# Performance work log

Hardware: AMD Instinct MI355X
Metric: run time of the kernel (lower is better)

The kernel has to match this reference:

```python
"""Hybrid decoder trunk: parallel gMLP chunked spatial gating and an RG-LRU recurrence, merged by sigmoid gates, followed by a convolutional gated FFN.

Input  x: (BATCH, SEQ, D_MODEL) float32.
Output  : (BATCH, SEQ, D_MODEL) = final RMSNorm of the residual stream after DEPTH layers.
Each layer:
  h = RMSNorm(x)
  [u | v | x_r | y_r | gA | gB] = h @ W_in            (one combined projection)
  A: y_a = gelu(u) * (tril(W_s) @_chunk LN(gelu(v)) + b_s), with 128-position chunks and 8 head groups
  B: y_b = RG-LRU(causal_conv4(x_r)) * gelu(y_r), with 16 block-diagonal heads
  x += (sigmoid(gA) * (y_a @ P_A) + sigmoid(gB) * (y_b @ P_B)) @ W_out
  x += W_down(gelu(c_g) * c_v), where [c_g | c_v] = causal_conv3(RMSNorm(x) @ W_up)
"""
import jax, jax.numpy as jnp
from jax import lax

D_MODEL = 4096
BATCH = 4
SEQ = 2048
DEPTH = 1

SG_WIDTH = 2048
SG_GROUPS = 8
SG_GROUP_DIM = SG_WIDTH // SG_GROUPS
CHUNK = 128
LRU_WIDTH = 4096
LRU_HEADS = 16
LRU_HEAD_DIM = LRU_WIDTH // LRU_HEADS
LRU_CONV = 4
LRU_C = 8.0
FFN_WIDTH = 3 * D_MODEL
FFN_CONV = 3
EPS = 1e-6
IN_SPLITS = [SG_WIDTH, 2 * SG_WIDTH, 2 * SG_WIDTH + LRU_WIDTH, 2 * SG_WIDTH + 2 * LRU_WIDTH,
             2 * SG_WIDTH + 2 * LRU_WIDTH + D_MODEL]
IN_COLS = 2 * SG_WIDTH + 2 * LRU_WIDTH + 2 * D_MODEL


def rmsnorm(x, g):
    xf = x.astype(jnp.float32)
    var = jnp.mean(xf * xf, axis=-1, keepdims=True)
    return (xf * lax.rsqrt(var + EPS) * g.astype(jnp.float32)).astype(x.dtype)


def layernorm(x, g, b):
    xf = x.astype(jnp.float32)
    mu = jnp.mean(xf, axis=-1, keepdims=True)
    xc = xf - mu
    var = jnp.mean(xc * xc, axis=-1, keepdims=True)
    return (xc * lax.rsqrt(var + EPS) * g.astype(jnp.float32) + b.astype(jnp.float32)).astype(x.dtype)


def causal_dwconv(x, w, b):
    K = w.shape[0]
    S = x.shape[1]
    xp = jnp.pad(x, ((0, 0), (K - 1, 0), (0, 0)))
    w = w.astype(x.dtype)
    out = xp[:, 0:S] * w[0]
    for k in range(1, K):
        out = out + xp[:, k:k + S] * w[k]
    return out + b.astype(x.dtype)


def spatial_gating(u, v, ln_g, ln_b, w_s, b_s):
    B, S, _ = u.shape
    vn = layernorm(v, ln_g, ln_b).reshape(B, S // CHUNK, CHUNK, SG_GROUPS, SG_GROUP_DIM)
    mask = jnp.tril(jnp.ones((CHUNK, CHUNK), dtype=bool))
    w = jnp.where(mask, w_s, 0.0).astype(vn.dtype)
    mixed = jnp.einsum('gts,bcsgd->bctgd', w, vn) + b_s.T.astype(vn.dtype)[:, :, None]
    return u * mixed.reshape(B, S, SG_WIDTH)


def rg_lru(x, w_a, b_a, w_x, b_x, lam):
    B, S, W = x.shape
    xf = x.astype(jnp.float32)
    xh = xf.reshape(B, S, LRU_HEADS, LRU_HEAD_DIM)
    rec_gate = jax.nn.sigmoid(jnp.einsum('bshi,hij->bshj', xh, w_a.astype(jnp.float32)).reshape(B, S, W)
                              + b_a.astype(jnp.float32))
    in_gate = jax.nn.sigmoid(jnp.einsum('bshi,hij->bshj', xh, w_x.astype(jnp.float32)).reshape(B, S, W)
                             + b_x.astype(jnp.float32))
    log_a = -LRU_C * rec_gate * jax.nn.softplus(-lam.astype(jnp.float32))
    a = jnp.exp(log_a)
    gated_x = jnp.sqrt(-jnp.expm1(2.0 * log_a)) * (in_gate * xf)

    def combine(left, right):
        a1, b1 = left
        a2, b2 = right
        return a1 * a2, a2 * b1 + b2

    _, h = lax.associative_scan(combine, (a, gated_x), axis=1)
    return h.astype(x.dtype)


def hybrid_layer(x, g_mix, w_in, sg_ln_g, sg_ln_b, sg_w, sg_b, lru_conv_w, lru_conv_b,
                 lru_wa, lru_ba, lru_wx, lru_bx, lru_lam, p_sg, p_lru, w_out,
                 g_ffn, w_up, ffn_conv_w, ffn_conv_b, w_down):
    h = rmsnorm(x, g_mix)
    proj = h @ w_in.astype(h.dtype)
    z_u, z_v, x_r, y_r, gate_a, gate_b = jnp.split(proj, IN_SPLITS, axis=-1)
    y_a = spatial_gating(jax.nn.gelu(z_u), jax.nn.gelu(z_v), sg_ln_g, sg_ln_b, sg_w, sg_b)
    x_r = causal_dwconv(x_r, lru_conv_w, lru_conv_b)
    y_b = rg_lru(x_r, lru_wa, lru_ba, lru_wx, lru_bx, lru_lam) * jax.nn.gelu(y_r)
    merged = (jax.nn.sigmoid(gate_a) * (y_a @ p_sg.astype(y_a.dtype))
              + jax.nn.sigmoid(gate_b) * (y_b @ p_lru.astype(y_b.dtype)))
    x = x + merged @ w_out.astype(merged.dtype)
    h = rmsnorm(x, g_ffn)
    up = causal_dwconv(h @ w_up.astype(h.dtype), ffn_conv_w, ffn_conv_b)
    c_gate, c_val = jnp.split(up, 2, axis=-1)
    x = x + (jax.nn.gelu(c_gate) * c_val) @ w_down.astype(up.dtype)
    return x


def setup_inputs(seed: int = 0) -> dict:
    key = jax.random.key(seed)
    ks = jax.random.split(key, 24)
    f32 = jnp.float32
    L = DEPTH

    def nrm(k, shape, scale):
        return jax.random.normal(k, shape, f32) * scale

    a0 = jax.random.uniform(ks[14], (L, LRU_WIDTH), f32, 0.9, 0.999)
    p = a0 ** (1.0 / LRU_C)
    lru_lam = jnp.log(p) - jnp.log1p(-p)
    return {
        "x": nrm(ks[0], (BATCH, SEQ, D_MODEL), 1.0),
        "g_mix": 1.0 + nrm(ks[1], (L, D_MODEL), 0.02),
        "w_in": nrm(ks[2], (L, D_MODEL, IN_COLS), D_MODEL ** -0.5),
        "sg_ln_g": 1.0 + nrm(ks[3], (L, SG_WIDTH), 0.02),
        "sg_ln_b": nrm(ks[4], (L, SG_WIDTH), 0.02),
        "sg_w": nrm(ks[5], (L, SG_GROUPS, CHUNK, CHUNK), CHUNK ** -0.5),
        "sg_b": 1.0 + nrm(ks[6], (L, SG_GROUPS, CHUNK), 0.02),
        "lru_conv_w": nrm(ks[7], (L, LRU_CONV, LRU_WIDTH), LRU_CONV ** -0.5),
        "lru_conv_b": nrm(ks[8], (L, LRU_WIDTH), 0.02),
        "lru_wa": nrm(ks[9], (L, LRU_HEADS, LRU_HEAD_DIM, LRU_HEAD_DIM), LRU_HEAD_DIM ** -0.5),
        "lru_ba": nrm(ks[10], (L, LRU_WIDTH), 0.02),
        "lru_wx": nrm(ks[11], (L, LRU_HEADS, LRU_HEAD_DIM, LRU_HEAD_DIM), LRU_HEAD_DIM ** -0.5),
        "lru_bx": nrm(ks[12], (L, LRU_WIDTH), 0.02),
        "lru_lam": lru_lam,
        "p_sg": nrm(ks[15], (L, SG_WIDTH, D_MODEL), SG_WIDTH ** -0.5),
        "p_lru": nrm(ks[16], (L, LRU_WIDTH, D_MODEL), LRU_WIDTH ** -0.5),
        "w_out": nrm(ks[17], (L, D_MODEL, D_MODEL), D_MODEL ** -0.5),
        "g_ffn": 1.0 + nrm(ks[18], (L, D_MODEL), 0.02),
        "w_up": nrm(ks[19], (L, D_MODEL, 2 * FFN_WIDTH), D_MODEL ** -0.5),
        "ffn_conv_w": nrm(ks[20], (L, FFN_CONV, 2 * FFN_WIDTH), FFN_CONV ** -0.5),
        "ffn_conv_b": nrm(ks[21], (L, 2 * FFN_WIDTH), 0.02),
        "w_down": nrm(ks[22], (L, FFN_WIDTH, D_MODEL), FFN_WIDTH ** -0.5),
        "g_final": 1.0 + nrm(ks[23], (D_MODEL,), 0.02),
    }


def reference(x, g_mix, w_in, sg_ln_g, sg_ln_b, sg_w, sg_b, lru_conv_w, lru_conv_b,
              lru_wa, lru_ba, lru_wx, lru_bx, lru_lam, p_sg, p_lru, w_out,
              g_ffn, w_up, ffn_conv_w, ffn_conv_b, w_down, g_final):
    for l in range(DEPTH):
        x = hybrid_layer(x, g_mix[l], w_in[l], sg_ln_g[l], sg_ln_b[l], sg_w[l], sg_b[l],
                         lru_conv_w[l], lru_conv_b[l], lru_wa[l], lru_ba[l], lru_wx[l], lru_bx[l],
                         lru_lam[l], p_sg[l], p_lru[l], w_out[l], g_ffn[l], w_up[l],
                         ffn_conv_w[l], ffn_conv_b[l], w_down[l])
    return rmsnorm(x, g_final)
```

## Files before the change

### kernel.hip

```cpp
#include <hip/hip_runtime.h>
#include <cstdio>
#include <cstdint>

#ifndef MK_N_LAUNCHES
#define MK_N_LAUNCHES 1
#endif

namespace pg8 {
#define PG8_LAS __attribute__((address_space(3)))
typedef unsigned short bf16_t;
typedef short bf16x8 __attribute__((ext_vector_type(8)));
typedef float f32x4 __attribute__((ext_vector_type(4)));
typedef unsigned u32x4 __attribute__((ext_vector_type(4)));
typedef unsigned u32x2 __attribute__((ext_vector_type(2)));
constexpr int BM = 256, BK = 64, HALF = 128, HTB = HALF * BK * 2  , STAGE_BYTES = 8 * HTB, NXCD = 8, WGM = 8;

__host__ __device__ __forceinline__ int lds_byte(int r, int c) { const int st = (r >> 4) * 2 + (c >> 5), rr = r & 15, cc = c & 31, ob = rr * 64 + cc * 2; return st * 1024 + (ob ^ (((ob >> 9) & 1) << 5)); }
__host__ __device__ __forceinline__ void stage_rc(int b, int& R, int& C) { const int st = b / 1024, sb = b % 1024, swz = sb ^ (((sb >> 9) & 1) << 5); R = (st >> 1) * 16 + swz / 64; C = (st & 1) * 32 + (swz % 64) / 2; }
__host__ __device__ __forceinline__ int perm32(int rho) { const int n = rho >> 4, i = rho & 15; return 8 * (i >> 2) + 4 * n + (i & 3); }

struct Unit { int pm, pn; };
struct Gemm { const bf16_t* A; const bf16_t* Bt; int M, N, K; };

struct StaticOrder {
    int nM, nN, nwg, G, c;
    __host__ __device__ void init(int M, int N, int G_, int c_) { nM = M / BM; nN = N / BM; nwg = nM * nN; G = G_; c = c_; }
    __host__ __device__ bool next(int i, Unit& u) const {
        const long L = (long)i * G + c; if (L >= nwg) return false;
        int wgid = (int)L; { const int q = nwg / NXCD, r = nwg % NXCD, xcd = wgid % NXCD, off = wgid / NXCD; wgid = (xcd < r ? xcd * (q + 1) : r * (q + 1) + (xcd - r) * q) + off; }
        const int nig = WGM * nN, gid = wgid / nig, fm = gid * WGM, gsz = (nM - fm) < WGM ? (nM - fm) : WGM;
        u.pm = fm + ((wgid % nig) % gsz); u.pn = (wgid % nig) / gsz; return true;
    }
    __device__ __forceinline__ void a_ready(const Unit&) const {}
    __device__ __forceinline__ void done(const Unit&) const {}
};

__device__ __forceinline__ unsigned cvt_pk_bf16(float lo, float hi) { unsigned r; asm volatile("v_cvt_pk_bf16_f32 %0, %1, %2" : "=v"(r) : "v"(lo), "v"(hi)); return r; }
__device__ __forceinline__ float bf_lo(unsigned w) { return __uint_as_float(w << 16); }
__device__ __forceinline__ float bf_hi(unsigned w) { return __uint_as_float(w & 0xffff0000u); }
__device__ __forceinline__ float sigmoid_f(float z) { return __builtin_amdgcn_rcpf(1.0f + __builtin_amdgcn_exp2f(-1.4426950409f * z)); }
__device__ __forceinline__ float gelu_tanh_f(float v) { const float z = 1.5957691216f * (v + 0.044715f * v * v * v); return v * sigmoid_f(z); }


struct EpiProj {
    static constexpr bool PERM = true, AFTER_DRAIN = false, PERMA = false;
    bf16_t *GU, *GV, *XR, *GYR, *SGA, *SGB; float *vsum, *vsq;
    __device__ __forceinline__ void operator()(const f32x4 (&acc)[2][2][4][2], const Unit& u, int wr, int wc, int fr, int fq) const {
        const int pn = u.pn; bf16_t* base; int ldc, colt, act;
        if (pn < 8)       { base = GU;  ldc = 2048; colt = pn * 256;        act = 1; }
        else if (pn < 16) { base = GV;  ldc = 2048; colt = (pn - 8) * 256;  act = 1; }
        else if (pn < 32) { base = XR;  ldc = 4096; colt = (pn - 16) * 256; act = 0; }
        else if (pn < 48) { base = GYR; ldc = 4096; colt = (pn - 32) * 256; act = 1; }
        else if (pn < 64) { base = SGA; ldc = 4096; colt = (pn - 48) * 256; act = 2; }
        else              { base = SGB; ldc = 4096; colt = (pn - 64) * 256; act = 2; }
        const bool st = (pn >= 8) && (pn < 16);
        const int row0 = u.pm * BM + wr * 64 + fr, col0 = colt + wc * 32 + 8 * fq;
#pragma unroll
        for (int ai = 0; ai < 2; ++ai)
#pragma unroll
            for (int m = 0; m < 4; ++m) { const int row = row0 + ai * HALF + m * 16; bf16_t* rowp = base + (size_t)row * ldc + col0; float s = 0.f, q = 0.f;
#pragma unroll
                for (int bj = 0; bj < 2; ++bj) { f32x4 v0 = acc[ai][bj][m][0], v1 = acc[ai][bj][m][1];
                    if (act == 1) {
#pragma unroll
                        for (int j = 0; j < 4; ++j) { v0[j] = gelu_tanh_f(v0[j]); v1[j] = gelu_tanh_f(v1[j]); } }
                    else if (act == 2) {
#pragma unroll
                        for (int j = 0; j < 4; ++j) { v0[j] = sigmoid_f(v0[j]); v1[j] = sigmoid_f(v1[j]); } }
                    if (st) {
#pragma unroll
                        for (int j = 0; j < 4; ++j) { s += v0[j] + v1[j]; q += v0[j] * v0[j] + v1[j] * v1[j]; } }
                    u32x4 w; w.x = cvt_pk_bf16(v0[0], v0[1]); w.y = cvt_pk_bf16(v0[2], v0[3]); w.z = cvt_pk_bf16(v1[0], v1[1]); w.w = cvt_pk_bf16(v1[2], v1[3]);
                    *(u32x4*)(rowp + bj * HALF) = w; }
                if (st) { s += __shfl_xor(s, 16); s += __shfl_xor(s, 32); q += __shfl_xor(q, 16); q += __shfl_xor(q, 32);
                    if (fq == 0) { unsafeAtomicAdd(vsum + row, s); unsafeAtomicAdd(vsq + row, q); } } }
    }
};
struct EpiPA {
    static constexpr bool PERM = true, AFTER_DRAIN = false, PERMA = false;
    const bf16_t* SG; float* M1;
    __device__ __forceinline__ void operator()(const f32x4 (&acc)[2][2][4][2], const Unit& u, int wr, int wc, int fr, int fq) const {
        const int row0 = u.pm * BM + wr * 64 + fr, col0 = u.pn * BM + wc * 32 + 8 * fq;
#pragma unroll
        for (int ai = 0; ai < 2; ++ai)
#pragma unroll
            for (int m = 0; m < 4; ++m) { const size_t off = (size_t)(row0 + ai * HALF + m * 16) * 4096 + col0;
#pragma unroll
                for (int bj = 0; bj < 2; ++bj) { const u32x4 g = *(const u32x4*)(SG + off + bj * HALF); const f32x4 a0 = acc[ai][bj][m][0], a1 = acc[ai][bj][m][1];
                    f32x4 o0, o1; o0[0] = a0[0] * bf_lo(g.x); o0[1] = a0[1] * bf_hi(g.x); o0[2] = a0[2] * bf_lo(g.y); o0[3] = a0[3] * bf_hi(g.y);
                    o1[0] = a1[0] * bf_lo(g.z); o1[1] = a1[1] * bf_hi(g.z); o1[2] = a1[2] * bf_lo(g.w); o1[3] = a1[3] * bf_hi(g.w);
                    *(f32x4*)(M1 + off + bj * HALF) = o0; *(f32x4*)(M1 + off + bj * HALF + 4) = o1; } }
    }
};
struct EpiPB {
    static constexpr bool PERM = true, AFTER_DRAIN = false, PERMA = false;
    const bf16_t* SG; const float* M1; bf16_t* O;
    __device__ __forceinline__ void operator()(const f32x4 (&acc)[2][2][4][2], const Unit& u, int wr, int wc, int fr, int fq) const {
        const int row0 = u.pm * BM + wr * 64 + fr, col0 = u.pn * BM + wc * 32 + 8 * fq;
#pragma unroll
        for (int ai = 0; ai < 2; ++ai)
#pragma unroll
            for (int m = 0; m < 4; ++m) { const size_t off = (size_t)(row0 + ai * HALF + m * 16) * 4096 + col0;
#pragma unroll
                for (int bj = 0; bj < 2; ++bj) { const u32x4 g = *(const u32x4*)(SG + off + bj * HALF); const f32x4 a0 = acc[ai][bj][m][0], a1 = acc[ai][bj][m][1];
                    const f32x4 p0 = *(const f32x4*)(M1 + off + bj * HALF), p1 = *(const f32x4*)(M1 + off + bj * HALF + 4);
                    u32x4 w; w.x = cvt_pk_bf16(p0[0] + a0[0] * bf_lo(g.x), p0[1] + a0[1] * bf_hi(g.x)); w.y = cvt_pk_bf16(p0[2] + a0[2] * bf_lo(g.y), p0[3] + a0[3] * bf_hi(g.y));
                    w.z = cvt_pk_bf16(p1[0] + a1[0] * bf_lo(g.z), p1[1] + a1[1] * bf_hi(g.z)); w.w = cvt_pk_bf16(p1[2] + a1[2] * bf_lo(g.w), p1[3] + a1[3] * bf_hi(g.w));
                    *(u32x4*)(O + off + bj * HALF) = w; } }
    }
};
template <bool WITH_B> struct EpiResid {
    static constexpr bool PERM = true, AFTER_DRAIN = false, PERMA = false;
    const float* XI; float* XO; bf16_t* XB; const float* gain; float* rowss;
    __device__ __forceinline__ void operator()(const f32x4 (&acc)[2][2][4][2], const Unit& u, int wr, int wc, int fr, int fq) const {
        const int row0 = u.pm * BM + wr * 64 + fr, col0 = u.pn * BM + wc * 32 + 8 * fq;
        f32x4 gv[2][2];
        if (WITH_B) {
#pragma unroll
            for (int bj = 0; bj < 2; ++bj) { gv[bj][0] = *(const f32x4*)(gain + col0 + bj * HALF); gv[bj][1] = *(const f32x4*)(gain + col0 + bj * HALF + 4); } }
#pragma unroll
        for (int ai = 0; ai < 2; ++ai)
#pragma unroll
            for (int m = 0; m < 4; ++m) { const int row = row0 + ai * HALF + m * 16; const size_t off = (size_t)row * 4096 + col0; float q = 0.f;
#pragma unroll
                for (int bj = 0; bj < 2; ++bj) { const f32x4 x0 = *(const f32x4*)(XI + off + bj * HALF) + acc[ai][bj][m][0], x1 = *(const f32x4*)(XI + off + bj * HALF + 4) + acc[ai][bj][m][1];
                    *(f32x4*)(XO + off + bj * HALF) = x0; *(f32x4*)(XO + off + bj * HALF + 4) = x1;
#pragma unroll
                    for (int j = 0; j < 4; ++j) q += x0[j] * x0[j] + x1[j] * x1[j];
                    if (WITH_B) { const f32x4 y0 = x0 * gv[bj][0], y1 = x1 * gv[bj][1]; u32x4 w; w.x = cvt_pk_bf16(y0[0], y0[1]); w.y = cvt_pk_bf16(y0[2], y0[3]); w.z = cvt_pk_bf16(y1[0], y1[1]); w.w = cvt_pk_bf16(y1[2], y1[3]);
                        *(u32x4*)(XB + off + bj * HALF) = w; } }
                q += __shfl_xor(q, 16); q += __shfl_xor(q, 32);
                if (fq == 0) unsafeAtomicAdd(rowss + row, q); }
    }
};
__device__ __forceinline__ float dpp_shr1(float old, float x) { return __int_as_float(__builtin_amdgcn_update_dpp(__float_as_int(old), __float_as_int(x), 0x111, 0xf, 0xf, false)); }
__device__ __forceinline__ float gelu_mul(float g, float v) {
    const float t = g * (-2.3022082f + -0.10294324f * g * g);
    return g * v * __builtin_amdgcn_rcpf(1.0f + __builtin_amdgcn_exp2f(t)); }
struct EpiUpGate {
    static constexpr bool PERM = true, AFTER_DRAIN = false, PERMA = true;
    bf16_t* G; const float* rowss; const float* cw; const float* cb; float* HEAD; float* TAIL; PG8_LAS float* halo;
    __device__ __forceinline__ void operator()(f32x4 (&acc)[2][2][4][2], const Unit& u, int wr, int wc, int fr, int fq) const {
        const int row0 = u.pm * BM + wr * 64 + 4 * fr;
        const int cbase = u.pn * 128 + wc * 32 + 8 * fq;
        f32x4 wg[3], wv[3], bg, bv;
#pragma unroll
        for (int k = 0; k < 3; ++k) { wg[k] = *(const f32x4*)(cw + (size_t)k * 24576 + cbase); wv[k] = *(const f32x4*)(cw + (size_t)k * 24576 + 12288 + cbase); }
        bg = *(const f32x4*)(cb + cbase); bv = *(const f32x4*)(cb + 12288 + cbase);
#pragma unroll
        for (int ai = 0; ai < 2; ++ai) { const f32x4 q = *(const f32x4*)(rowss + row0 + ai * HALF);
#pragma unroll
            for (int m = 0; m < 4; ++m) { const float rs = 1.0f / sqrtf(q[m] * (1.0f / 4096.0f) + 1e-6f);
#pragma unroll
                for (int bj = 0; bj < 2; ++bj) { acc[ai][bj][m][0] *= rs; acc[ai][bj][m][1] *= rs; } } }
        const size_t tb = ((size_t)(u.pm * 96 + u.pn) * 2) * 256;
#pragma unroll
        for (int ai = 0; ai < 2; ++ai) { const int blk = 2 * ai + wr;
            if (fr == 15) {
#pragma unroll
                for (int bj = 0; bj < 2; ++bj)
#pragma unroll
                    for (int n = 0; n < 2; ++n)
#pragma unroll
                        for (int mm = 0; mm < 2; ++mm) { const f32x4 v = acc[ai][bj][2 + mm][n];
#pragma unroll
                            for (int e = 0; e < 4; ++e) halo[((blk * 4 + wc) * 4 + fq) * 32 + (bj * 8 + n * 4 + e) * 2 + mm] = v[e];
                            if (blk == 3) *(f32x4*)(TAIL + tb + (size_t)mm * 256 + bj * HALF + wc * 32 + 8 * fq + 4 * n) = v; } }
            if (blk == 0 && fr == 0) {
#pragma unroll
                for (int bj = 0; bj < 2; ++bj)
#pragma unroll
                    for (int n = 0; n < 2; ++n)
#pragma unroll
                        for (int mm = 0; mm < 2; ++mm) *(f32x4*)(HEAD + tb + (size_t)mm * 256 + bj * HALF + wc * 32 + 8 * fq + 4 * n) = acc[0][bj][mm][n]; } }
        asm volatile("s_waitcnt lgkmcnt(0)" ::: "memory"); __builtin_amdgcn_s_barrier(); asm volatile("" ::: "memory");
#pragma unroll
        for (int n = 0; n < 2; ++n) {
            if (n == 1) {
#pragma unroll
                for (int k = 0; k < 3; ++k) { wg[k] = *(const f32x4*)(cw + (size_t)k * 24576 + cbase + 4); wv[k] = *(const f32x4*)(cw + (size_t)k * 24576 + 12288 + cbase + 4); }
                bg = *(const f32x4*)(cb + cbase + 4); bv = *(const f32x4*)(cb + 12288 + cbase + 4); }
#pragma unroll
            for (int ai = 0; ai < 2; ++ai) { const int blk = 2 * ai + wr; const int pblk = blk > 0 ? blk - 1 : 0; const float hz = blk > 0 ? 1.0f : 0.0f;
                f32x4 q2[2], q3[2];
#pragma unroll
                for (int bj = 0; bj < 2; ++bj) {
                    const PG8_LAS f32x4* hp = (const PG8_LAS f32x4*)(halo + ((pblk * 4 + wc) * 4 + fq) * 32 + (bj * 8 + n * 4) * 2);
                    const f32x4 ha = hp[0] * hz, hb = hp[1] * hz;
                    q2[bj][0] = dpp_shr1(ha[0], acc[ai][bj][2][n][0]); q3[bj][0] = dpp_shr1(ha[1], acc[ai][bj][3][n][0]);
                    q2[bj][1] = dpp_shr1(ha[2], acc[ai][bj][2][n][1]); q3[bj][1] = dpp_shr1(ha[3], acc[ai][bj][3][n][1]);
                    q2[bj][2] = dpp_shr1(hb[0], acc[ai][bj][2][n][2]); q3[bj][2] = dpp_shr1(hb[1], acc[ai][bj][3][n][2]);
                    q2[bj][3] = dpp_shr1(hb[2], acc[ai][bj][2][n][3]); q3[bj][3] = dpp_shr1(hb[3], acc[ai][bj][3][n][3]); }
#pragma unroll
                for (int m = 0; m < 4; ++m) { const int row = row0 + ai * HALF + m;
                    const f32x4 s1g = (m == 0) ? q3[0] : acc[ai][0][m > 0 ? m - 1 : 0][n], s2g = (m == 0) ? q2[0] : (m == 1) ? q3[0] : acc[ai][0][m > 1 ? m - 2 : 0][n];
                    const f32x4 s1v = (m == 0) ? q3[1] : acc[ai][1][m > 0 ? m - 1 : 0][n], s2v = (m == 0) ? q2[1] : (m == 1) ? q3[1] : acc[ai][1][m > 1 ? m - 2 : 0][n];
                    const f32x4 cgt = bg + wg[0] * s2g + wg[1] * s1g + wg[2] * acc[ai][0][m][n], cvl = bv + wv[0] * s2v + wv[1] * s1v + wv[2] * acc[ai][1][m][n];
                    float o[4];
#pragma unroll
                    for (int e = 0; e < 4; ++e) o[e] = gelu_mul(cgt[e], cvl[e]);
                    u32x2 w; w.x = cvt_pk_bf16(o[0], o[1]); w.y = cvt_pk_bf16(o[2], o[3]);
                    *(u32x2*)(G + (size_t)row * 12288 + cbase + 4 * n) = w; } } }
    }
};

template <class Epi, class Sched, bool ALIGN_EPI = false, bool SP2 = false>
__device__ __forceinline__ void gemm_phase(PG8_LAS unsigned char* lds, const Gemm g, const Sched& S, const Epi& E) {
    int tid = threadIdx.x; asm volatile("" : "+v"(tid));
    const int wid = __builtin_amdgcn_readfirstlane(tid >> 6), lane = tid & 63, wr = wid >> 2, wc = wid & 3, fr = lane & 15, fq = lane >> 4;
    const int K = g.K, nt = K / BK;
    unsigned voffA[2], voffB[2];
#pragma unroll
    for (int i = 0; i < 2; ++i) { int R, C; stage_rc(tid * 16 + i * 8192, R, C); const int Rb = Epi::PERM ? ((R & ~31) + perm32(R & 31)) : R;
        const int Ra = Epi::PERMA ? ((R & 64) + 4 * (R & 15) + ((R >> 4) & 3)) : R;
        voffA[i] = (unsigned)(Ra * K + C) * 2u; voffB[i] = (unsigned)(Rb * K + C) * 2u; }
    const size_t kstep = (size_t)(BK * 2);
    const size_t hstep = (size_t)HALF * K * 2;
    const size_t tstep = 2 * hstep;
    const unsigned ldsw = (unsigned)wid * 1024u;
    const int aoff = lds_byte(wr * 64 + fr, fq * 8), boff = lds_byte(wc * 32 + fr, fq * 8);
#define PG8_SA(b, h) (((b) * 2 + (h)) * HTB)
#define PG8_SB(b, h) ((4 + (b) * 2 + (h)) * HTB)
#define PG8_STAGE(bufoff, gbase, voff) do { _Pragma("unroll") for (int _i = 0; _i < 2; ++_i) \
        __builtin_amdgcn_global_load_lds((const unsigned*)((const char*)(gbase) + (voff)[_i]), (PG8_LAS unsigned*)(lds + (bufoff) + ldsw + _i * 8192), 16, 0, 0); } while (0)
#define PG8_LDA(dst, b, h) do { _Pragma("unroll") for (int m = 0; m < 4; ++m) _Pragma("unroll") for (int k = 0; k < 2; ++k) dst[m][k] = *(const PG8_LAS bf16x8*)(lds + PG8_SA(b, h) + aoff + m * 2048 + k * 1024); } while (0)
#define PG8_LDB(dst, b, h) do { _Pragma("unroll") for (int n = 0; n < 2; ++n) _Pragma("unroll") for (int k = 0; k < 2; ++k) dst[n][k] = *(const PG8_LAS bf16x8*)(lds + PG8_SB(b, h) + boff + n * 2048 + k * 1024); } while (0)
#define PG8_MMA(ai, bj, At, Bt) do { __builtin_amdgcn_s_setprio(1); _Pragma("unroll") for (int m = 0; m < 4; ++m) _Pragma("unroll") for (int n = 0; n < 2; ++n) _Pragma("unroll") for (int k = 0; k < 2; ++k) \
        acc[ai][bj][m][n] = __builtin_amdgcn_mfma_f32_16x16x32_bf16(Bt[n][k], At[m][k], acc[ai][bj][m][n], 0, 0, 0); __builtin_amdgcn_s_setprio(0); } while (0)
#define PG8_WAIT_V(n) asm volatile("s_waitcnt vmcnt(" #n ")" ::: "memory")
#define PG8_WAIT_L(n) asm volatile("s_waitcnt lgkmcnt(" #n ")" ::: "memory")
#define PG8_BAR __builtin_amdgcn_s_barrier()
#define PG8_SCHED __builtin_amdgcn_sched_barrier(0)
    Unit cur, nxt; int ui = 0;
    if (!S.next(0, cur)) return;
    f32x4 acc[2][2][4][2];
#pragma unroll
    for (int a = 0; a < 2; ++a)
#pragma unroll
        for (int b = 0; b < 2; ++b)
#pragma unroll
            for (int m = 0; m < 4; ++m)
#pragma unroll
                for (int n = 0; n < 2; ++n) acc[a][b][m][n] = (f32x4){0.f, 0.f, 0.f, 0.f};
    bf16x8 At[4][2], B0[2][2], B1[2][2];
    const char* cA = (const char*)g.A + (size_t)cur.pm * tstep; const char* cB = (const char*)g.Bt + (size_t)cur.pn * tstep;
    S.a_ready(cur);
    if constexpr (SP2) {
        PG8_STAGE(PG8_SB(0, 0), cB, voffB); PG8_STAGE(PG8_SB(0, 1), cB + hstep, voffB); PG8_STAGE(PG8_SA(0, 0), cA, voffA); PG8_STAGE(PG8_SA(0, 1), cA + hstep, voffA);
        if (wr == 1) PG8_BAR;
        PG8_WAIT_V(2); PG8_BAR;
        PG8_STAGE(PG8_SB(1, 0), cB + kstep, voffB); PG8_STAGE(PG8_SA(1, 0), cA + kstep, voffA); PG8_STAGE(PG8_SB(1, 1), cB + hstep + kstep, voffB);
        PG8_WAIT_V(6); PG8_BAR;
    } else {
        PG8_STAGE(PG8_SB(0, 0), cB, voffB); PG8_STAGE(PG8_SA(0, 0), cA, voffA); PG8_STAGE(PG8_SB(0, 1), cB + hstep, voffB); PG8_STAGE(PG8_SA(0, 1), cA + hstep, voffA);
        if (wr == 1) PG8_BAR;
        PG8_WAIT_V(4); PG8_BAR;
        PG8_STAGE(PG8_SB(1, 0), cB + kstep, voffB); PG8_STAGE(PG8_SA(1, 0), cA + kstep, voffA); PG8_STAGE(PG8_SB(1, 1), cB + hstep + kstep, voffB);
        PG8_WAIT_V(6); PG8_BAR;
    }
    for (;;) {
        const bool has_next = S.next(ui + 1, nxt);
        const char* nA = has_next ? (const char*)g.A + (size_t)nxt.pm * tstep : cA; const char* nB = has_next ? (const char*)g.Bt + (size_t)nxt.pn * tstep : cB;
        for (int t = 0; t < nt; t += 2) {
            const bool last = (t == nt - 2);
            const char* a1 = cA + (size_t)(t + 1) * kstep;
            const char* a2 = last ? nA : cA + (size_t)(t + 2) * kstep; const char* b2 = last ? nB : cB + (size_t)(t + 2) * kstep;
            const char* a3 = a2 + kstep; const char* b3 = b2 + kstep;
            if (last && has_next) S.a_ready(nxt);
            if constexpr (SP2) {
            PG8_LDB(B0, 0, 0); PG8_LDB(B1, 0, 1); PG8_SCHED; PG8_LDA(At, 0, 0); PG8_STAGE(PG8_SA(1, 1), a1 + hstep, voffA);
            PG8_WAIT_V(8); PG8_WAIT_L(0); PG8_BAR; PG8_MMA(0, 0, At, B0); PG8_MMA(0, 1, At, B1); PG8_BAR; PG8_SCHED;
            PG8_LDA(At, 0, 1); PG8_STAGE(PG8_SB(0, 0), b2, voffB); PG8_STAGE(PG8_SB(0, 1), b2 + hstep, voffB); PG8_STAGE(PG8_SA(0, 0), a2, voffA);
            PG8_WAIT_V(8); PG8_WAIT_L(0); PG8_BAR; PG8_MMA(1, 0, At, B0); PG8_MMA(1, 1, At, B1); PG8_BAR; PG8_SCHED;
            PG8_LDB(B0, 1, 0); PG8_LDB(B1, 1, 1); PG8_SCHED; PG8_LDA(At, 1, 0); PG8_STAGE(PG8_SA(0, 1), a2 + hstep, voffA);
            PG8_WAIT_V(8); PG8_WAIT_L(0); PG8_BAR; PG8_MMA(0, 0, At, B0); PG8_MMA(0, 1, At, B1); PG8_BAR; PG8_SCHED;
            PG8_LDA(At, 1, 1); PG8_STAGE(PG8_SB(1, 0), b3, voffB); PG8_STAGE(PG8_SB(1, 1), b3 + hstep, voffB); PG8_STAGE(PG8_SA(1, 0), a3, voffA);
            PG8_WAIT_V(8); PG8_WAIT_L(0); PG8_BAR; PG8_MMA(1, 0, At, B0); PG8_MMA(1, 1, At, B1); PG8_BAR; PG8_SCHED;
            } else {
            PG8_LDB(B0, 0, 0); PG8_SCHED; PG8_LDA(At, 0, 0); PG8_STAGE(PG8_SA(1, 1), a1 + hstep, voffA);
            PG8_WAIT_L(8); PG8_BAR; PG8_WAIT_L(0); PG8_MMA(0, 0, At, B0); PG8_BAR; PG8_SCHED;
            PG8_LDB(B1, 0, 1); PG8_STAGE(PG8_SB(0, 0), b2, voffB);
            PG8_BAR; PG8_WAIT_L(0); PG8_MMA(0, 1, At, B1); PG8_BAR;
            PG8_LDA(At, 0, 1); PG8_STAGE(PG8_SA(0, 0), a2, voffA);
            PG8_BAR; PG8_WAIT_L(0); PG8_MMA(1, 0, At, B0); PG8_BAR; PG8_SCHED;
            PG8_STAGE(PG8_SB(0, 1), b2 + hstep, voffB);
            PG8_WAIT_V(6); PG8_BAR; PG8_MMA(1, 1, At, B1); PG8_BAR;
            PG8_LDB(B0, 1, 0); PG8_SCHED; PG8_LDA(At, 1, 0); PG8_STAGE(PG8_SA(0, 1), a2 + hstep, voffA);
            PG8_WAIT_L(8); PG8_BAR; PG8_WAIT_L(0); PG8_MMA(0, 0, At, B0); PG8_BAR; PG8_SCHED;
            PG8_LDB(B1, 1, 1); PG8_STAGE(PG8_SB(1, 0), b3, voffB);
            PG8_BAR; PG8_WAIT_L(0); PG8_MMA(0, 1, At, B1); PG8_BAR;
            PG8_LDA(At, 1, 1); PG8_STAGE(PG8_SA(1, 0), a3, voffA);
            PG8_BAR; PG8_WAIT_L(0); PG8_MMA(1, 0, At, B0); PG8_BAR; PG8_SCHED;
            PG8_STAGE(PG8_SB(1, 1), b3 + hstep, voffB);
            PG8_WAIT_V(6); PG8_BAR; PG8_MMA(1, 1, At, B1); PG8_BAR;
            }
        }
        if constexpr (ALIGN_EPI) { if (wr == 0) PG8_BAR; }
        E(acc, cur, wr, wc, fr, fq); S.done(cur);
        if (!has_next) break;
#pragma unroll
        for (int a = 0; a < 2; ++a)
#pragma unroll
            for (int b = 0; b < 2; ++b)
#pragma unroll
                for (int m = 0; m < 4; ++m)
#pragma unroll
                    for (int n = 0; n < 2; ++n) acc[a][b][m][n] = (f32x4){0.f, 0.f, 0.f, 0.f};
        cur = nxt; cA = nA; cB = nB; ++ui;
        if constexpr (ALIGN_EPI) { if (wr == 1) PG8_BAR; }
    }
    PG8_WAIT_V(0);
    if constexpr (!ALIGN_EPI) { if (wr == 0) PG8_BAR; }
    PG8_BAR;
#undef PG8_SA
#undef PG8_SB
#undef PG8_STAGE
#undef PG8_LDA
#undef PG8_LDB
#undef PG8_MMA
#undef PG8_WAIT_V
#undef PG8_WAIT_L
#undef PG8_BAR
#undef PG8_SCHED
}
}

#ifndef PG8_SP2
#define PG8_SP2 true
#endif
#ifndef PG8_ALIGN
#define PG8_ALIGN true
#endif

constexpr int NWAVES = 8;
constexpr int N_LAUNCHES = MK_N_LAUNCHES;
constexpr int NPH = 9;
constexpr int DM = 4096, SEQ = 2048, NB = 4, M = NB * SEQ;
constexpr int SGW = 2048, SGD = 256, CHUNK = 128;
constexpr int LW = 4096, LH = 16, LHD = 256;
constexpr int FFW = 12288, UPN = 2 * FFW, INC = 20480;
constexpr float EPS = 1e-6f;

constexpr size_t MiB = 1u << 20;
constexpr size_t WS_CTL = 0, CTL_ZERO_BYTES = 1 * MiB;
constexpr size_t WS_WIN = 2 * MiB, WS_WUP = 162 * MiB, WS_WDN = 354 * MiB, WS_PA = 450 * MiB, WS_PB = 466 * MiB, WS_WOUT = 498 * MiB, WS_WA = 530 * MiB, WS_WX = 532 * MiB;
constexpr size_t WS_H = 536 * MiB, WS_GU = 600 * MiB, WS_GV = 632 * MiB, WS_XR = 664 * MiB, WS_GYR = 728 * MiB, WS_SGA = 792 * MiB, WS_SGB = 856 * MiB;
constexpr size_t WS_YA = 920 * MiB, WS_YB = 952 * MiB, WS_M1 = 1016 * MiB, WS_MRG = 1144 * MiB, WS_X1 = 1208 * MiB, WS_X1B = 1336 * MiB, WS_END = 1400 * MiB;
constexpr size_t WS_HEAD = 536 * MiB, WS_TAIL = 544 * MiB;
constexpr size_t WS_G = 920 * MiB;
static_assert(WS_TAIL + (size_t)32 * 96 * 2 * 256 * 4 <= WS_GU && WS_G + (size_t)M * FFW * 2 <= WS_MRG, "overlay map");
constexpr int CW_TMO = 0;
constexpr int CW_BAR = 4096;
constexpr int CW_VSUM = 16384, CW_VSQ = CW_VSUM + M, CW_RSS2 = CW_VSQ + M, CW_RSS3 = CW_RSS2 + M, CW_DUMMY = CW_RSS3 + M;
static_assert((CW_DUMMY + 2 * M) * 4 <= (int)CTL_ZERO_BYTES, "CTL words inside the memset region");

constexpr int LDS_BYTES = 155648;
constexpr int MISC_OFF = 154624;
constexpr int HALO_OFF = 131072;

#define LAS __attribute__((address_space(3)))
typedef unsigned short bf16;
typedef float f32x4 __attribute__((ext_vector_type(4)));
typedef unsigned u32x4 __attribute__((ext_vector_type(4)));
typedef unsigned u32x2 __attribute__((ext_vector_type(2)));
typedef short bf16x8 __attribute__((ext_vector_type(8)));
#define LDS_WAIT() asm volatile("s_waitcnt lgkmcnt(0)" ::: "memory")
#define VM_WAIT() asm volatile("s_waitcnt vmcnt(0)" ::: "memory")
#define LDS_BARRIER() do { asm volatile("s_waitcnt lgkmcnt(0)" ::: "memory"); __builtin_amdgcn_s_barrier(); asm volatile("" ::: "memory"); } while (0)
using pg8::cvt_pk_bf16; using pg8::bf_lo; using pg8::bf_hi; using pg8::sigmoid_f; using pg8::gelu_tanh_f;

#define XB_TMO      128
#define XB_XCNT(j)  (256  + 64 * (j))
#define XB_XSUB(j)  (1280 + 64 * (j))
#define XB_XGEN(j)  (2304 + 64 * (j))
#define XB_TOP      3328
#define XB_TOPGEN   3392
#define XCD_BAR_WORDS 3456
#define XB_SPIN_CAP (1u << 18)
__device__ __forceinline__ unsigned xb_ld(unsigned* p)              { return __hip_atomic_load(p, __ATOMIC_RELAXED, __HIP_MEMORY_SCOPE_AGENT); }
__device__ __forceinline__ unsigned xb_add(unsigned* p, unsigned v) { return __hip_atomic_fetch_add(p, v, __ATOMIC_RELAXED, __HIP_MEMORY_SCOPE_AGENT); }
__device__ __forceinline__ unsigned xb_xcc_id() { return (unsigned)__builtin_amdgcn_s_getreg((3 << 11) | 20) & 0xFu; }
#define XB_SPIN(cond, bar) do { unsigned _sp = 0; while (cond) { __builtin_amdgcn_s_sleep(1); \
    if ((++_sp & 255u) == 0u) { if (xb_ld(&(bar)[XB_TMO])) break; if (_sp > XB_SPIN_CAP) { atomicAdd(&(bar)[XB_TMO], 1u); break; } } } } while (0)
struct XcdBarrier { unsigned* bar; unsigned x; volatile LAS unsigned* st; };
__device__ __forceinline__ XcdBarrier xcd_barrier_post(unsigned* bar, volatile LAS unsigned* st) {
    XcdBarrier b; b.bar = bar; b.x = xb_xcc_id(); b.st = st;
    if (threadIdx.x == 0) (void)xb_add(&bar[XB_XCNT(b.x)], 1u);
    return b;
}
__device__ __forceinline__ void xcd_barrier_complete(unsigned* bar, unsigned x, unsigned& nloc, unsigned& nx) {
    const unsigned G = gridDim.x * gridDim.y * gridDim.z;
    unsigned sum, cnt, mine, sp = 0u;
    for (;;) {
        sum = 0u; cnt = 0u; mine = 0u;
#pragma unroll
        for (unsigned j = 0; j < 16; ++j) { const unsigned c = xb_ld(&bar[XB_XCNT(j)]); sum += c; cnt += (c > 0u) ? 1u : 0u; mine = (j == x) ? c : mine; }
        if (sum == G) break;
        __builtin_amdgcn_s_sleep(1);
        if ((++sp & 255u) == 0u) { if (xb_ld(&bar[XB_TMO])) break; if (sp > XB_SPIN_CAP) { atomicAdd(&bar[XB_TMO], 1u); break; } }
    }
    nloc = mine > 0u ? mine : 1u; nx = cnt > 0u ? cnt : 1u;
}
__device__ __forceinline__ void xcd_barrier(const XcdBarrier& b) {
    asm volatile("s_waitcnt vmcnt(0)" ::: "memory");
    __syncthreads();
    if (threadIdx.x == 0) {
        unsigned* bar = b.bar;
        __builtin_amdgcn_s_waitcnt(0);
        unsigned nloc = b.st[0], nx = b.st[1];
        if (nloc == 0u) { xcd_barrier_complete(bar, b.x, nloc, nx); b.st[0] = nloc; b.st[1] = nx; }
        const unsigned old = xb_add(&bar[XB_XSUB(b.x)], 1u);
        const unsigned gen = old / nloc;
        if (old + 1u == (gen + 1u) * nloc) {
            __builtin_amdgcn_fence(__ATOMIC_RELEASE, "agent");
            asm volatile("s_waitcnt vmcnt(0)" ::: "memory");
            const unsigned og = xb_add(&bar[XB_TOP], 1u);
            const unsigned tg = og / nx;
            if (og + 1u == (tg + 1u) * nx) xb_add(&bar[XB_TOPGEN], 1u);
            else XB_SPIN(xb_ld(&bar[XB_TOPGEN]) == tg, bar);
            __builtin_amdgcn_fence(__ATOMIC_ACQUIRE, "agent");
            xb_add(&bar[XB_XGEN(b.x)], 1u);
            asm volatile("s_waitcnt vmcnt(0)" ::: "memory");
        } else {
            XB_SPIN(xb_ld(&bar[XB_XGEN(b.x)]) == gen, bar);
            __builtin_amdgcn_fence(__ATOMIC_ACQUIRE, "agent");
            asm volatile("s_waitcnt vmcnt(0)" ::: "memory");
        }
    }
    __syncthreads();
}

__device__ __forceinline__ int opaque_tid() { int t = threadIdx.x; asm volatile("" : "+v"(t)); return t; }
__device__ __forceinline__ float wave_sum(float v) {
#pragma unroll
    for (int o = 1; o < 64; o <<= 1) v += __shfl_xor(v, o);
    return v;
}
__device__ __forceinline__ void tr_tile(const float* __restrict__ W, int ldw, bf16* __restrict__ WT, int ldt, int k0, int n0, int dn0, LAS unsigned* scr, int lane) {
    const int nl = (lane & 15) * 4, kq = lane >> 4;
    f32x4 v[16];
#pragma unroll
    for (int i = 0; i < 8; ++i)
#pragma unroll
        for (int h = 0; h < 2; ++h) v[2 * i + h] = *(const f32x4*)(W + (size_t)(k0 + 8 * i + 2 * kq + h) * ldw + n0 + nl);
#pragma unroll
    for (int i = 0; i < 8; ++i)
#pragma unroll
        for (int j = 0; j < 4; ++j) scr[(nl + j) * 33 + 4 * i + kq] = cvt_pk_bf16(v[2 * i][j], v[2 * i + 1][j]);
    LDS_WAIT(); asm volatile("" ::: "memory");
    const int c = lane & 7, nr = lane >> 3;
#pragma unroll
    for (int it = 0; it < 8; ++it) { const int n = 8 * it + nr; const LAS unsigned* s = scr + n * 33 + 4 * c;
        u32x4 o; o.x = s[0]; o.y = s[1]; o.z = s[2]; o.w = s[3];
        *(u32x4*)(WT + (size_t)(dn0 + n) * ldt + k0 + 8 * c) = o; }
    LDS_WAIT(); asm volatile("" ::: "memory");
}

struct Args { const float* in[23]; float* out; unsigned char* ws; int ph_lo, ph_hi; };

__device__ __forceinline__ void p0_prologue(const Args& a, LAS unsigned char* lds, int vcu, int G) {
    const int tid = opaque_tid(), lane = tid & 63, wave = __builtin_amdgcn_readfirstlane(tid >> 6);
    unsigned char* ws = a.ws;
    LAS unsigned* scr = (LAS unsigned*)(lds + wave * 8448);
    const int gw = vcu * NWAVES + wave, NGW = G * NWAVES;
    constexpr int T_IN = (DM / 64) * (INC / 64), T_UP = (DM / 64) * (UPN / 64), T_DN = (FFW / 64) * (DM / 64), T_PA = (SGW / 64) * (DM / 64), T_PB = (LW / 64) * (DM / 64), T_WO = (DM / 64) * (DM / 64), T_G = LH * 16;
    constexpr int NT = T_IN + T_UP + T_DN + T_PA + T_PB + T_WO + 2 * T_G;
    for (int it = gw; it < NT; it += NGW) {
        int r = it;
        if (r < T_IN) { const int nb = INC / 64; tr_tile(a.in[2], INC, (bf16*)(ws + WS_WIN), DM, 64 * (r / nb), 64 * (r % nb), 64 * (r % nb), scr, lane); continue; } r -= T_IN;
        if (r < T_UP) { const int nb = UPN / 64; const int n0 = 64 * (r % nb); const int ch = (n0 < FFW) ? n0 : n0 - FFW; const int dn0 = (ch >> 7) * 256 + (ch & 127) + ((n0 < FFW) ? 0 : 128);
          tr_tile(a.in[18], UPN, (bf16*)(ws + WS_WUP), DM, 64 * (r / nb), n0, dn0, scr, lane); continue; } r -= T_UP;
        if (r < T_DN) { const int nb = DM / 64; tr_tile(a.in[21], DM, (bf16*)(ws + WS_WDN), FFW, 64 * (r / nb), 64 * (r % nb), 64 * (r % nb), scr, lane); continue; } r -= T_DN;
        if (r < T_PA) { const int nb = DM / 64; tr_tile(a.in[14], DM, (bf16*)(ws + WS_PA), SGW, 64 * (r / nb), 64 * (r % nb), 64 * (r % nb), scr, lane); continue; } r -= T_PA;
        if (r < T_PB) { const int nb = DM / 64; tr_tile(a.in[15], DM, (bf16*)(ws + WS_PB), LW, 64 * (r / nb), 64 * (r % nb), 64 * (r % nb), scr, lane); continue; } r -= T_PB;
        if (r < T_WO) { const int nb = DM / 64; tr_tile(a.in[16], DM, (bf16*)(ws + WS_WOUT), DM, 64 * (r / nb), 64 * (r % nb), 64 * (r % nb), scr, lane); continue; } r -= T_WO;
        if (r < T_G) { const int hd = r >> 4, t = r & 15; tr_tile(a.in[9] + (size_t)hd * LHD * LHD, LHD, (bf16*)(ws + WS_WA) + (size_t)hd * LHD * LHD, LHD, 64 * (t >> 2), 64 * (t & 3), 64 * (t & 3), scr, lane); continue; } r -= T_G;
        { const int hd = r >> 4, t = r & 15; tr_tile(a.in[11] + (size_t)hd * LHD * LHD, LHD, (bf16*)(ws + WS_WX) + (size_t)hd * LHD * LHD, LHD, 64 * (t >> 2), 64 * (t & 3), 64 * (t & 3), scr, lane); }
    }
    const float* x = a.in[0]; const f32x4* gm = (const f32x4*)a.in[1] + lane; bf16* H = (bf16*)(ws + WS_H);
    for (int m = gw; m < M; m += NGW) {
        const f32x4* xr = (const f32x4*)(x + (size_t)m * DM) + lane; f32x4 v[16]; float s = 0.f;
#pragma unroll
        for (int j = 0; j < 16; ++j) { v[j] = xr[64 * j]; s += (v[j][0] * v[j][0] + v[j][1] * v[j][1]) + (v[j][2] * v[j][2] + v[j][3] * v[j][3]); }
        const float rs = 1.0f / sqrtf(wave_sum(s) * (1.0f / DM) + EPS);
        u32x2* o = (u32x2*)(H + (size_t)m * DM) + lane;
#pragma unroll
        for (int j = 0; j < 16; ++j) { const f32x4 g = gm[64 * j]; u32x2 w; w.x = cvt_pk_bf16(v[j][0] * rs * g[0], v[j][1] * rs * g[1]); w.y = cvt_pk_bf16(v[j][2] * rs * g[2], v[j][3] * rs * g[3]); o[64 * j] = w; }
    }
}

constexpr int MA_PITCH = 272;
constexpr int MA_WT = 0, MA_VN = 128 * MA_PITCH;
__device__ __forceinline__ void mixer_a_unit(const Args& a, LAS unsigned char* lds, int unit) {
    const int tid = opaque_tid(), lane = tid & 63, wave = __builtin_amdgcn_readfirstlane(tid >> 6);
    unsigned char* ws = a.ws;
    const int g = unit & 7, bc = unit >> 3;
    const int R0 = bc * CHUNK, C0 = g * SGD;
    const bf16* GU = (const bf16*)(ws + WS_GU); const bf16* GV = (const bf16*)(ws + WS_GV); bf16* YA = (bf16*)(ws + WS_YA);
    const float* vsum = (const float*)(ws + WS_CTL) + CW_VSUM; const float* vsq = (const float*)(ws + WS_CTL) + CW_VSQ;
    { const int t = tid >> 2, sq = tid & 3; const float* src = a.in[5] + ((size_t)g * CHUNK + t) * CHUNK + 32 * sq;
#pragma unroll
      for (int i = 0; i < 4; ++i) { const f32x4 w0 = *(const f32x4*)(src + 8 * i), w1 = *(const f32x4*)(src + 8 * i + 4); const int s0 = 32 * sq + 8 * i;
          float e[8] = {w0[0], w0[1], w0[2], w0[3], w1[0], w1[1], w1[2], w1[3]};
#pragma unroll
          for (int j = 0; j < 8; ++j) e[j] = (s0 + j <= t) ? e[j] : 0.f;
          u32x4 o; o.x = cvt_pk_bf16(e[0], e[1]); o.y = cvt_pk_bf16(e[2], e[3]); o.z = cvt_pk_bf16(e[4], e[5]); o.w = cvt_pk_bf16(e[6], e[7]);
          *(LAS u32x4*)(lds + MA_WT + t * MA_PITCH + s0 * 2) = o; } }
    { const int s0 = 2 * lane; const int r0 = R0 + s0;
      const float mu0 = vsum[r0] * (1.0f / SGW), mu1 = vsum[r0 + 1] * (1.0f / SGW);
      const float rs0 = 1.0f / sqrtf(fmaxf(vsq[r0] * (1.0f / SGW) - mu0 * mu0, 0.f) + EPS), rs1 = 1.0f / sqrtf(fmaxf(vsq[r0 + 1] * (1.0f / SGW) - mu1 * mu1, 0.f) + EPS);
#pragma unroll
      for (int it = 0; it < 4; ++it) { const int cg = wave * 4 + it; const int col = C0 + 8 * cg;
          const u32x4 q0 = *(const u32x4*)(GV + (size_t)r0 * SGW + col), q1 = *(const u32x4*)(GV + (size_t)(r0 + 1) * SGW + col);
          const f32x4 lg0 = *(const f32x4*)(a.in[3] + col), lg1 = *(const f32x4*)(a.in[3] + col + 4), lb0 = *(const f32x4*)(a.in[4] + col), lb1 = *(const f32x4*)(a.in[4] + col + 4);
          const float x0[8] = {bf_lo(q0.x), bf_hi(q0.x), bf_lo(q0.y), bf_hi(q0.y), bf_lo(q0.z), bf_hi(q0.z), bf_lo(q0.w), bf_hi(q0.w)};
          const float x1[8] = {bf_lo(q1.x), bf_hi(q1.x), bf_lo(q1.y), bf_hi(q1.y), bf_lo(q1.z), bf_hi(q1.z), bf_lo(q1.w), bf_hi(q1.w)};
          const float lg[8] = {lg0[0], lg0[1], lg0[2], lg0[3], lg1[0], lg1[1], lg1[2], lg1[3]}, lb[8] = {lb0[0], lb0[1], lb0[2], lb0[3], lb1[0], lb1[1], lb1[2], lb1[3]};
#pragma unroll
          for (int j = 0; j < 8; ++j) { const float n0 = (x0[j] - mu0) * rs0 * lg[j] + lb[j], n1 = (x1[j] - mu1) * rs1 * lg[j] + lb[j];
              *(LAS unsigned*)(lds + MA_VN + (8 * cg + j) * MA_PITCH + 4 * lane) = cvt_pk_bf16(n0, n1); } } }
    LDS_WAIT(); __syncthreads();
    const int fr = lane & 15, fq = lane >> 4;
    f32x4 acc[8][2];
#pragma unroll
    for (int m = 0; m < 8; ++m) { acc[m][0] = (f32x4){0.f, 0.f, 0.f, 0.f}; acc[m][1] = (f32x4){0.f, 0.f, 0.f, 0.f}; }
#pragma unroll
    for (int ks = 0; ks < 4; ++ks) {
        bf16x8 vf[2];
#pragma unroll
        for (int n = 0; n < 2; ++n) vf[n] = *(const LAS bf16x8*)(lds + MA_VN + (32 * wave + 16 * n + fr) * MA_PITCH + (32 * ks + 8 * fq) * 2);
#pragma unroll
        for (int m = 0; m < 8; ++m) { if (32 * ks > 16 * m + 15) continue;
            const bf16x8 wf = *(const LAS bf16x8*)(lds + MA_WT + (16 * m + fr) * MA_PITCH + (32 * ks + 8 * fq) * 2);
#pragma unroll
            for (int n = 0; n < 2; ++n) acc[m][n] = __builtin_amdgcn_mfma_f32_16x16x32_bf16(vf[n], wf, acc[m][n], 0, 0, 0); }
    }
#pragma unroll
    for (int m = 0; m < 8; ++m) { const int t = 16 * m + fr; const float bs = a.in[6][g * CHUNK + t];
#pragma unroll
        for (int n = 0; n < 2; ++n) { const size_t off = (size_t)(R0 + t) * SGW + C0 + 32 * wave + 16 * n + 4 * fq; const u32x2 gu = *(const u32x2*)(GU + off);
            u32x2 o; o.x = cvt_pk_bf16(bf_lo(gu.x) * (acc[m][n][0] + bs), bf_hi(gu.x) * (acc[m][n][1] + bs)); o.y = cvt_pk_bf16(bf_lo(gu.y) * (acc[m][n][2] + bs), bf_hi(gu.y) * (acc[m][n][3] + bs));
            *(u32x2*)(YA + off) = o; } }
    __syncthreads();
}

constexpr int MB_XPITCH = 528;
constexpr int MB_XC = 0, MB_AG = 128 * MB_XPITCH  , MB_CTAB = MB_AG + 128 * 65 * 8  ;
static_assert(MB_CTAB + 5 * 256 * 4 <= MISC_OFF, "mixer B LDS map");
typedef float f32x2 __attribute__((ext_vector_type(2)));
__device__ __forceinline__ void mixer_b_unit(const Args& a, LAS unsigned char* lds, int unit) {
    const int tid = opaque_tid(), lane = tid & 63, wave = __builtin_amdgcn_readfirstlane(tid >> 6);
    unsigned char* ws = a.ws;
    const int q = unit & 3, hd = (unit >> 2) & 15, b = unit >> 6;
    const int HC = hd * LHD, OC = HC + 64 * q;
    const bf16* XR = (const bf16*)(ws + WS_XR); const bf16* GYR = (const bf16*)(ws + WS_GYR); bf16* YB = (bf16*)(ws + WS_YB);
    const bf16* WaT = (const bf16*)(ws + WS_WA) + (size_t)hd * LHD * LHD; const bf16* WxT = (const bf16*)(ws + WS_WX) + (size_t)hd * LHD * LHD;
    const int fr = lane & 15, fq = lane >> 4, cb = wave & 3, rh = wave >> 2;
    bf16x8 bfa[8], bfx[8];
#pragma unroll
    for (int ks = 0; ks < 8; ++ks) { const size_t o = (size_t)(64 * q + 16 * cb + fr) * LHD + 32 * ks + 8 * fq; bfa[ks] = *(const bf16x8*)(WaT + o); bfx[ks] = *(const bf16x8*)(WxT + o); }
    float ba[4], bx[4], sp[4];
#pragma unroll
    for (int e = 0; e < 4; ++e) { const int col = OC + 16 * cb + 4 * fq + e; ba[e] = a.in[10][col]; bx[e] = a.in[12][col]; sp[e] = -8.0f * log1pf(expf(-a.in[13][col])); }
    const int cg = tid & 31, rg = tid >> 5;
    LAS float* ctab = (LAS float*)(lds + MB_CTAB);
    for (int i = tid; i < 5 * LHD; i += NWAVES * 64) { const int k = i >> 8, c = i & 255; ctab[i] = (k < 4) ? a.in[7][(size_t)k * LW + HC + c] : a.in[8][HC + c]; }
    LAS f32x2* ag = (LAS f32x2*)(lds + MB_AG);
    const int c8 = lane & 7, rgp = lane >> 3;
    float carry = 0.f;
    const bf16* xrp = XR + ((size_t)b * SEQ + 8 * rg) * LW + HC + 8 * cg;
    u32x4 raw[11];
#pragma unroll
    for (int i = 0; i < 11; ++i) raw[i] = (8 * rg - 3 + i >= 0) ? *(const u32x4*)(xrp + (ptrdiff_t)(i - 3) * LW) : (u32x4){0u, 0u, 0u, 0u};
    LDS_WAIT(); __syncthreads();
    for (int step = 0; step < SEQ / 128; ++step) {
        const int t0 = step * 128; const size_t rowbase = (size_t)b * SEQ + t0;
        { f32x4 cw[5][2];
#pragma unroll
          for (int k = 0; k < 5; ++k) { cw[k][0] = *(const LAS f32x4*)(ctab + k * LHD + 8 * cg); cw[k][1] = *(const LAS f32x4*)(ctab + k * LHD + 8 * cg + 4); }
#pragma unroll
          for (int r = 0; r < 8; ++r) { float o[8];
#pragma unroll
              for (int j = 0; j < 8; ++j) o[j] = cw[4][j >> 2][j & 3];
#pragma unroll
              for (int k = 0; k < 4; ++k) { const u32x4 w = raw[r + k];
                  o[0] += cw[k][0][0] * bf_lo(w.x); o[1] += cw[k][0][1] * bf_hi(w.x); o[2] += cw[k][0][2] * bf_lo(w.y); o[3] += cw[k][0][3] * bf_hi(w.y);
                  o[4] += cw[k][1][0] * bf_lo(w.z); o[5] += cw[k][1][1] * bf_hi(w.z); o[6] += cw[k][1][2] * bf_lo(w.w); o[7] += cw[k][1][3] * bf_hi(w.w); }
              u32x4 p; p.x = cvt_pk_bf16(o[0], o[1]); p.y = cvt_pk_bf16(o[2], o[3]); p.z = cvt_pk_bf16(o[4], o[5]); p.w = cvt_pk_bf16(o[6], o[7]);
              *(LAS u32x4*)(lds + MB_XC + (8 * rg + r) * MB_XPITCH + 16 * cg) = p; } }
        if (step + 1 < SEQ / 128) {
#pragma unroll
            for (int i = 0; i < 11; ++i) raw[i] = *(const u32x4*)(xrp + (ptrdiff_t)(t0 + 128 + i - 3) * LW); }
        const size_t gb = (rowbase + 16 * rgp) * LW + OC + 8 * wave + c8;
        unsigned short yr[16];
#pragma unroll
        for (int i = 0; i < 16; ++i) yr[i] = GYR[gb + (size_t)i * LW];
        LDS_BARRIER();
        { f32x4 ca[4], cx[4];
#pragma unroll
          for (int m = 0; m < 4; ++m) { ca[m] = (f32x4){0.f, 0.f, 0.f, 0.f}; cx[m] = (f32x4){0.f, 0.f, 0.f, 0.f}; }
#pragma unroll
          for (int ks = 0; ks < 8; ++ks)
#pragma unroll
              for (int m = 0; m < 4; ++m) { const bf16x8 af = *(const LAS bf16x8*)(lds + MB_XC + (64 * rh + 16 * m + fr) * MB_XPITCH + (32 * ks + 8 * fq) * 2);
                  ca[m] = __builtin_amdgcn_mfma_f32_16x16x32_bf16(bfa[ks], af, ca[m], 0, 0, 0); cx[m] = __builtin_amdgcn_mfma_f32_16x16x32_bf16(bfx[ks], af, cx[m], 0, 0, 0); }
#pragma unroll
          for (int m = 0; m < 4; ++m) { const int r = 64 * rh + 16 * m + fr; const int cl = 16 * cb + 4 * fq;
              const u32x2 xw = *(const LAS u32x2*)(lds + MB_XC + r * MB_XPITCH + (64 * q + cl) * 2);
              const float xv[4] = {bf_lo(xw.x), bf_hi(xw.x), bf_lo(xw.y), bf_hi(xw.y)};
#pragma unroll
              for (int e = 0; e < 4; ++e) { const float rgt = sigmoid_f(ca[m][e] + ba[e]), ig = sigmoid_f(cx[m][e] + bx[e]);
                  const float la = rgt * sp[e]; const float av = __builtin_amdgcn_exp2f(1.4426950409f * la);
                  const float y = 2.0f * la;
                  const float om = (y > -0.0625f) ? -y * (1.0f + y * (0.5f + y * (0.16666667f + y * 0.041666668f))) : (1.0f - av * av);
                  ag[r * 65 + cl + e] = (f32x2){av, __builtin_amdgcn_sqrtf(om) * ig * xv[e]}; } } }
        LDS_BARRIER();
        { f32x2 v[16]; float P = 1.f, Hh = 0.f;
#pragma unroll
          for (int i = 0; i < 16; ++i) { v[i] = ag[(16 * rgp + i) * 65 + 8 * wave + c8]; Hh = v[i].x * Hh + v[i].y; P *= v[i].x; }
#pragma unroll
          for (int d = 8; d < 64; d <<= 1) { const float Pp = __shfl_up(P, d), Hp = __shfl_up(Hh, d); if (lane >= d) { Hh = P * Hp + Hh; P = P * Pp; } }
          const float Pe = __shfl_up(P, 8), He = __shfl_up(Hh, 8);
          float c = (rgp == 0) ? carry : (Pe * carry + He);
          const float Pt = __shfl(P, 56 + c8), Ht = __shfl(Hh, 56 + c8);
          carry = Pt * carry + Ht;
#pragma unroll
          for (int i = 0; i < 16; ++i) { c = v[i].x * c + v[i].y; const float y = c * __uint_as_float((unsigned)yr[i] << 16); YB[gb + (size_t)i * LW] = (bf16)(cvt_pk_bf16(y, 0.f) & 0xffffu); } }
    }
    __syncthreads();
}

__device__ __forceinline__ void p6_fixup(const Args& a, int vcu, int G) {
    const int gt = vcu * (NWAVES * 64) + opaque_tid(), NT = G * NWAVES * 64;
    unsigned char* ws = a.ws; const float* HEAD = (const float*)(ws + WS_HEAD); const float* TAIL = (const float*)(ws + WS_TAIL); bf16* Gb = (bf16*)(ws + WS_G);
    const float* cw = a.in[19]; const float* cbv = a.in[20];
    for (int item = gt; item < 32 * 96 * 128; item += NT) {
        const int jj = item & 127, t = item >> 7, pn = t % 96, pm = t / 96; const int c = 128 * pn + jj;
        const float* hb = HEAD + ((size_t)(pm * 96 + pn) * 2) * 256;
        const float h0g = hb[jj], h1g = hb[256 + jj], h0v = hb[128 + jj], h1v = hb[256 + 128 + jj];
        float t0g = 0.f, t1g = 0.f, t0v = 0.f, t1v = 0.f;
        if (pm & 7) { const float* tb = TAIL + ((size_t)((pm - 1) * 96 + pn) * 2) * 256; t0g = tb[jj]; t1g = tb[256 + jj]; t0v = tb[128 + jj]; t1v = tb[256 + 128 + jj]; }
        const float wg0 = cw[c], wg1 = cw[UPN + c], wg2 = cw[2 * UPN + c], wv0 = cw[FFW + c], wv1 = cw[UPN + FFW + c], wv2 = cw[2 * UPN + FFW + c], bg = cbv[c], bv = cbv[FFW + c];
        const float g0 = bg + wg0 * t0g + wg1 * t1g + wg2 * h0g, v0 = bv + wv0 * t0v + wv1 * t1v + wv2 * h0v;
        const float g1 = bg + wg0 * t1g + wg1 * h0g + wg2 * h1g, v1 = bv + wv0 * t1v + wv1 * h0v + wv2 * h1v;
        Gb[(size_t)(256 * pm) * FFW + c] = (bf16)(cvt_pk_bf16(gelu_tanh_f(g0) * v0, 0.f) & 0xffffu);
        Gb[(size_t)(256 * pm + 1) * FFW + c] = (bf16)(cvt_pk_bf16(gelu_tanh_f(g1) * v1, 0.f) & 0xffffu);
    }
}

__device__ __forceinline__ void p8_final(const Args& a, int vcu, int G) {
    const int tid = opaque_tid(), lane = tid & 63, gw = vcu * NWAVES + __builtin_amdgcn_readfirstlane(tid >> 6), NGW = G * NWAVES;
    const float* rss = (const float*)(a.ws + WS_CTL) + CW_RSS3; const f32x4* gf = (const f32x4*)a.in[22] + lane;
    for (int m = gw; m < M; m += NGW) { const float rs = 1.0f / sqrtf(rss[m] * (1.0f / DM) + EPS); f32x4* o = (f32x4*)(a.out + (size_t)m * DM) + lane;
#pragma unroll
        for (int j = 0; j < 16; ++j) { const f32x4 v = o[64 * j], g = gf[64 * j]; o[64 * j] = v * rs * g; } }
}

__global__ void __launch_bounds__(NWAVES * 64, 2) hyb_fwd(Args args) {
    extern __shared__ __attribute__((aligned(16))) unsigned char lds_raw[];
    LAS unsigned char* lds = (LAS unsigned char*)lds_raw;
    volatile LAS unsigned* MISC = (volatile LAS unsigned*)(lds + MISC_OFF);
    const int tid = threadIdx.x;
    const int G = gridDim.x; const int bx = blockIdx.x; const int vcu = (G % 8 == 0) ? (bx % 8) * (G / 8) + bx / 8 : bx;
    unsigned char* ws = args.ws;
    unsigned* ctl = (unsigned*)(ws + WS_CTL);
    for (int u = tid; u < (LDS_BYTES - MISC_OFF) / 4; u += NWAVES * 64) ((LAS unsigned*)(lds + MISC_OFF))[u] = 0u;
    __syncthreads();
    XcdBarrier bar; bar.bar = ctl + CW_BAR; bar.x = 0; bar.st = nullptr;
    if (N_LAUNCHES == 1) bar = xcd_barrier_post(ctl + CW_BAR, MISC + 8);
#define GRID_BAR() do { if (N_LAUNCHES == 1) xcd_barrier(bar); } while (0)
    const int lo = args.ph_lo, hi = args.ph_hi;
#ifndef PH_MASK
#define PH_MASK 0x1ff
#endif
#ifndef REP_PH
#define REP_PH -1
#endif
#define NREP(k) ((REP_PH == (k)) ? 2 : 1)
#define IN(k) (((PH_MASK >> (k)) & 1) && lo <= (k) && (k) < hi)
#define BOTH(k) (IN(k) && IN((k) + 1))
    float* fctl = (float*)ctl;

    if (IN(0)) { for (int rep = 0; rep < NREP(0); ++rep) p0_prologue(args, lds, vcu, G); if (BOTH(0)) GRID_BAR(); }

    if (IN(1)) {
        pg8::Gemm g{(const bf16*)(ws + WS_H), (const bf16*)(ws + WS_WIN), M, INC, DM}; pg8::StaticOrder S; S.init(M, INC, G, bx);
        pg8::EpiProj E{(bf16*)(ws + WS_GU), (bf16*)(ws + WS_GV), (bf16*)(ws + WS_XR), (bf16*)(ws + WS_GYR), (bf16*)(ws + WS_SGA), (bf16*)(ws + WS_SGB), fctl + CW_VSUM, fctl + CW_VSQ};
        pg8::gemm_phase<pg8::EpiProj, pg8::StaticOrder, PG8_ALIGN, PG8_SP2>(lds, g, S, E);
        if (NREP(1) == 2) { pg8::EpiProj E2 = E; E2.vsum = fctl + CW_DUMMY; E2.vsq = fctl + CW_DUMMY + M; pg8::gemm_phase<pg8::EpiProj, pg8::StaticOrder, PG8_ALIGN, PG8_SP2>(lds, g, S, E2); }
        if (BOTH(1)) GRID_BAR();
    }

    if (IN(2)) {
        for (int rep = 0; rep < NREP(20); ++rep) for (int u = bx; u < NB * LH * 4; u += G) mixer_b_unit(args, lds, u);
        for (int rep = 0; rep < NREP(21); ++rep) for (int u = bx; u < NB * (SEQ / CHUNK) * 8; u += G) mixer_a_unit(args, lds, u);
        if (BOTH(2)) GRID_BAR();
    }

    if (IN(3)) {
        { pg8::Gemm g{(const bf16*)(ws + WS_YA), (const bf16*)(ws + WS_PA), M, DM, SGW}; pg8::StaticOrder S; S.init(M, DM, G, bx);
          pg8::EpiPA E{(const bf16*)(ws + WS_SGA), (float*)(ws + WS_M1)};
          pg8::gemm_phase<pg8::EpiPA, pg8::StaticOrder, PG8_ALIGN, PG8_SP2>(lds, g, S, E); }
        { pg8::Gemm g{(const bf16*)(ws + WS_YB), (const bf16*)(ws + WS_PB), M, DM, LW}; pg8::StaticOrder S; S.init(M, DM, G, bx);
          pg8::EpiPB E{(const bf16*)(ws + WS_SGB), (const float*)(ws + WS_M1), (bf16*)(ws + WS_MRG)};
          pg8::gemm_phase<pg8::EpiPB, pg8::StaticOrder, PG8_ALIGN, PG8_SP2>(lds, g, S, E); }
        if (NREP(3) == 2) {
        { pg8::Gemm g{(const bf16*)(ws + WS_YA), (const bf16*)(ws + WS_PA), M, DM, SGW}; pg8::StaticOrder S; S.init(M, DM, G, bx);
          pg8::EpiPA E{(const bf16*)(ws + WS_SGA), (float*)(ws + WS_M1)};
          pg8::gemm_phase<pg8::EpiPA, pg8::StaticOrder, PG8_ALIGN, PG8_SP2>(lds, g, S, E); }
        { pg8::Gemm g{(const bf16*)(ws + WS_YB), (const bf16*)(ws + WS_PB), M, DM, LW}; pg8::StaticOrder S; S.init(M, DM, G, bx);
          pg8::EpiPB E{(const bf16*)(ws + WS_SGB), (const float*)(ws + WS_M1), (bf16*)(ws + WS_MRG)};
          pg8::gemm_phase<pg8::EpiPB, pg8::StaticOrder, PG8_ALIGN, PG8_SP2>(lds, g, S, E); }
        }
        if (BOTH(3)) GRID_BAR();
    }

    if (IN(4)) {
        pg8::Gemm g{(const bf16*)(ws + WS_MRG), (const bf16*)(ws + WS_WOUT), M, DM, DM}; pg8::StaticOrder S; S.init(M, DM, G, bx);
        pg8::EpiResid<true> E{args.in[0], (float*)(ws + WS_X1), (bf16*)(ws + WS_X1B), args.in[17], fctl + CW_RSS2};
        pg8::gemm_phase<pg8::EpiResid<true>, pg8::StaticOrder, PG8_ALIGN, PG8_SP2>(lds, g, S, E);
        if (NREP(4) == 2) { pg8::EpiResid<true> E2 = E; E2.rowss = fctl + CW_DUMMY; pg8::gemm_phase<pg8::EpiResid<true>, pg8::StaticOrder, PG8_ALIGN, PG8_SP2>(lds, g, S, E2); }
        if (BOTH(4)) GRID_BAR();
    }

    if (IN(5)) {
        pg8::Gemm g{(const bf16*)(ws + WS_X1B), (const bf16*)(ws + WS_WUP), M, UPN, DM}; pg8::StaticOrder S; S.init(M, UPN, G, bx);
        pg8::EpiUpGate E{(bf16*)(ws + WS_G), fctl + CW_RSS2, args.in[19], args.in[20], (float*)(ws + WS_HEAD), (float*)(ws + WS_TAIL), (LAS float*)(lds + HALO_OFF)};
        pg8::gemm_phase<pg8::EpiUpGate, pg8::StaticOrder, PG8_ALIGN, PG8_SP2>(lds, g, S, E);
        if (NREP(5) == 2) pg8::gemm_phase<pg8::EpiUpGate, pg8::StaticOrder, PG8_ALIGN, PG8_SP2>(lds, g, S, E);
        if (BOTH(5)) GRID_BAR();
    }

    if (IN(6)) { for (int rep = 0; rep < NREP(6); ++rep) p6_fixup(args, vcu, G); if (BOTH(6)) GRID_BAR(); }

    if (IN(7)) {
        pg8::Gemm g{(const bf16*)(ws + WS_G), (const bf16*)(ws + WS_WDN), M, DM, FFW}; pg8::StaticOrder S; S.init(M, DM, G, bx);
        pg8::EpiResid<false> E{(const float*)(ws + WS_X1), args.out, nullptr, nullptr, fctl + CW_RSS3};
        pg8::gemm_phase<pg8::EpiResid<false>, pg8::StaticOrder, PG8_ALIGN, PG8_SP2>(lds, g, S, E);
        if (NREP(7) == 2) { pg8::EpiResid<false> E2 = E; E2.rowss = fctl + CW_DUMMY; pg8::gemm_phase<pg8::EpiResid<false>, pg8::StaticOrder, PG8_ALIGN, PG8_SP2>(lds, g, S, E2); }
        if (BOTH(7)) GRID_BAR();
    }

    if (IN(8)) p8_final(args, vcu, G);
#undef IN
#undef BOTH
#undef GRID_BAR
}

extern "C" void kernel_launch(void* const* d_in, const int* in_sizes, int n_in, void* d_out, int out_size, void* d_ws, size_t ws_size, hipStream_t stream) {
    static int grid = 0;
    if (grid == 0) {
        if (n_in != 23 || out_size != M * DM || ws_size < WS_END) { fprintf(stderr, "kernel_launch: unexpected shapes (n_in %d, out %d, ws %zu)\n", n_in, out_size, ws_size); grid = -1; return; }
        int dev = 0, cus = 0, per_cu = 0;
        if (hipGetDevice(&dev) != hipSuccess || hipDeviceGetAttribute(&cus, hipDeviceAttributeMultiprocessorCount, dev) != hipSuccess) { grid = -1; return; }
        if (hipFuncSetAttribute((const void*)hyb_fwd, hipFuncAttributeMaxDynamicSharedMemorySize, LDS_BYTES) != hipSuccess) { fprintf(stderr, "kernel_launch: hipFuncSetAttribute failed\n"); grid = -1; return; }
        if (hipOccupancyMaxActiveBlocksPerMultiprocessor(&per_cu, (const void*)hyb_fwd, NWAVES * 64, LDS_BYTES) != hipSuccess || per_cu < 1) { fprintf(stderr, "kernel_launch: occupancy query says %d\n", per_cu); }
        (void)hipGetLastError();
        grid = cus;
    }
    if (grid < 0) return;
    (void)in_sizes;
    (void)hipMemsetAsync((char*)d_ws + WS_CTL, 0, CTL_ZERO_BYTES, stream);
    Args a{};
    for (int i = 0; i < 23; ++i) a.in[i] = (const float*)d_in[i];
    a.out = (float*)d_out; a.ws = (unsigned char*)d_ws;
    if (N_LAUNCHES == 1) { a.ph_lo = 0; a.ph_hi = NPH; hipLaunchKernelGGL(hyb_fwd, dim3(grid), dim3(NWAVES * 64), LDS_BYTES, stream, a); }
    else for (int p = 0; p < NPH; ++p) { a.ph_lo = p; a.ph_hi = p + 1; hipLaunchKernelGGL(hyb_fwd, dim3(grid), dim3(NWAVES * 64), LDS_BYTES, stream, a); }
}
```

Baseline: 4.247 ms.

## Fuse P_A and P_B projections into one dual-K GEMM and slim residual epilogues

The two gate-weighted projections are merged into a single GEMM pass. Accumulators from the P_A K-loop are rescaled by sigmoid(gA)/sigmoid(gB) in the middle, the P_B loop continues into the same registers, and the epilogue multiplies by sigmoid(gB). This removes the fp32 M1 intermediate round trip and one GEMM epilogue. The g_ffn gain is folded into W_up during the in-kernel weight transpose. The mid-layer residual is now kept only as bf16 (X1B) instead of fp32, and the epilogue loads are software-prefetched. The trade-off is extra precision risk from the ratio trick (denominator clamped to 1e-20) and from bf16 residual storage.

```diff
diff --git a/kernel.hip b/kernel.hip
--- a/kernel.hip
+++ b/kernel.hip
@@ -76,61 +76,90 @@
                     if (fq == 0) { unsafeAtomicAdd(vsum + row, s); unsafeAtomicAdd(vsq + row, q); } } }
     }
 };
-struct EpiPA {
+struct EpiMerge {
     static constexpr bool PERM = true, AFTER_DRAIN = false, PERMA = false;
-    const bf16_t* SG; float* M1;
+    const bf16_t* SGA; const bf16_t* SGB; bf16_t* O;
+    __device__ __forceinline__ void mid(f32x4 (&acc)[2][2][4][2], const Unit& u, int wr, int wc, int fr, int fq) const {
+        asm volatile("" : "+v"(fr), "+v"(fq));
+        const int row0 = u.pm * BM + wr * 64 + fr, col0 = u.pn * BM + wc * 32 + 8 * fq;
+#pragma unroll
+        for (int ai = 0; ai < 2; ++ai)
+#pragma unroll
+            for (int m = 0; m < 4; ++m) { const size_t off = (size_t)(row0 + ai * HALF + m * 16) * 4096 + col0;
+#pragma unroll
+                for (int bj = 0; bj < 2; ++bj) { const u32x4 ga = *(const u32x4*)(SGA + off + bj * HALF), gb = *(const u32x4*)(SGB + off + bj * HALF);
+                    const unsigned wa[4] = {ga.x, ga.y, ga.z, ga.w}, wb[4] = {gb.x, gb.y, gb.z, gb.w};
+#pragma unroll
+                    for (int p = 0; p < 4; ++p) { const float rl = bf_lo(wa[p]) * __builtin_amdgcn_rcpf(fmaxf(bf_lo(wb[p]), 1e-20f)), rh = bf_hi(wa[p]) * __builtin_amdgcn_rcpf(fmaxf(bf_hi(wb[p]), 1e-20f));
+                        acc[ai][bj][m][p >> 1][(p & 1) * 2] *= rl; acc[ai][bj][m][p >> 1][(p & 1) * 2 + 1] *= rh; } }
+                if (m == 3) asm volatile("" : "+v"(acc[ai][0][0][0]), "+v"(acc[ai][0][0][1]), "+v"(acc[ai][1][0][0]), "+v"(acc[ai][1][0][1]), "+v"(acc[ai][0][1][0]), "+v"(acc[ai][0][1][1]), "+v"(acc[ai][1][1][0]), "+v"(acc[ai][1][1][1]), "+v"(acc[ai][0][2][0]), "+v"(acc[ai][0][2][1]), "+v"(acc[ai][1][2][0]), "+v"(acc[ai][1][2][1]), "+v"(acc[ai][0][3][0]), "+v"(acc[ai][0][3][1]), "+v"(acc[ai][1][3][0]), "+v"(acc[ai][1][3][1]) :: "memory"); }
+    }
     __device__ __forceinline__ void operator()(const f32x4 (&acc)[2][2][4][2], const Unit& u, int wr, int wc, int fr, int fq) const {
         const int row0 = u.pm * BM + wr * 64 + fr, col0 = u.pn * BM + wc * 32 + 8 * fq;
-#pragma unroll
-        for (int ai = 0; ai < 2; ++ai)
-#pragma unroll
-            for (int m = 0; m < 4; ++m) { const size_t off = (size_t)(row0 + ai * HALF + m * 16) * 4096 + col0;
-#pragma unroll
-                for (int bj = 0; bj < 2; ++bj) { const u32x4 g = *(const u32x4*)(SG + off + bj * HALF); const f32x4 a0 = acc[ai][bj][m][0], a1 = acc[ai][bj][m][1];
-                    f32x4 o0, o1; o0[0] = a0[0] * bf_lo(g.x); o0[1] = a0[1] * bf_hi(g.x); o0[2] = a0[2] * bf_lo(g.y); o0[3] = a0[3] * bf_hi(g.y);
-                    o1[0] = a1[0] * bf_lo(g.z); o1[1] = a1[1] * bf_hi(g.z); o1[2] = a1[2] * bf_lo(g.w); o1[3] = a1[3] * bf_hi(g.w);
-                    *(f32x4*)(M1 + off + bj * HALF) = o0; *(f32x4*)(M1 + off + bj * HALF + 4) = o1; } }
+        const bf16_t* gp = SGB + (size_t)row0 * 4096 + col0;
+        u32x4 gin[3][2];
+#define EPI_LOAD(g) do { const bf16_t* p_ = gp + (size_t)(((g) >> 2) * HALF + ((g) & 3) * 16) * 4096; gin[(g) % 3][0] = *(const u32x4*)(p_); gin[(g) % 3][1] = *(const u32x4*)(p_ + HALF); } while (0)
+        EPI_LOAD(0); EPI_LOAD(1);
+#pragma unroll
+        for (int gi = 0; gi < 8; ++gi) { const int ai = gi >> 2, m = gi & 3;
+            if (gi + 2 < 8) EPI_LOAD(gi + 2);
+            const size_t off = (size_t)(row0 + ai * HALF + m * 16) * 4096 + col0;
+#pragma unroll
+            for (int bj = 0; bj < 2; ++bj) { const u32x4 g = gin[gi % 3][bj]; const f32x4 a0 = acc[ai][bj][m][0], a1 = acc[ai][bj][m][1];
+                u32x4 w; w.x = cvt_pk_bf16(a0[0] * fmaxf(bf_lo(g.x), 1e-20f), a0[1] * fmaxf(bf_hi(g.x), 1e-20f)); w.y = cvt_pk_bf16(a0[2] * fmaxf(bf_lo(g.y), 1e-20f), a0[3] * fmaxf(bf_hi(g.y), 1e-20f));
+                w.z = cvt_pk_bf16(a1[0] * fmaxf(bf_lo(g.z), 1e-20f), a1[1] * fmaxf(bf_hi(g.z), 1e-20f)); w.w = cvt_pk_bf16(a1[2] * fmaxf(bf_lo(g.w), 1e-20f), a1[3] * fmaxf(bf_hi(g.w), 1e-20f));
+                *(u32x4*)(O + off + bj * HALF) = w; } }
+#undef EPI_LOAD
     }
 };
-struct EpiPB {
+struct EpiOut {
     static constexpr bool PERM = true, AFTER_DRAIN = false, PERMA = false;
-    const bf16_t* SG; const float* M1; bf16_t* O;
+    const float* XI; bf16_t* XB; float* rowss;
     __device__ __forceinline__ void operator()(const f32x4 (&acc)[2][2][4][2], const Unit& u, int wr, int wc, int fr, int fq) const {
         const int row0 = u.pm * BM + wr * 64 + fr, col0 = u.pn * BM + wc * 32 + 8 * fq;
-#pragma unroll
-        for (int ai = 0; ai < 2; ++ai)
-#pragma unroll
-            for (int m = 0; m < 4; ++m) { const size_t off = (size_t)(row0 + ai * HALF + m * 16) * 4096 + col0;
-#pragma unroll
-                for (int bj = 0; bj < 2; ++bj) { const u32x4 g = *(const u32x4*)(SG + off + bj * HALF); const f32x4 a0 = acc[ai][bj][m][0], a1 = acc[ai][bj][m][1];
-                    const f32x4 p0 = *(const f32x4*)(M1 + off + bj * HALF), p1 = *(const f32x4*)(M1 + off + bj * HALF + 4);
-                    u32x4 w; w.x = cvt_pk_bf16(p0[0] + a0[0] * bf_lo(g.x), p0[1] + a0[1] * bf_hi(g.x)); w.y = cvt_pk_bf16(p0[2] + a0[2] * bf_lo(g.y), p0[3] + a0[3] * bf_hi(g.y));
-                    w.z = cvt_pk_bf16(p1[0] + a1[0] * bf_lo(g.z), p1[1] + a1[1] * bf_hi(g.z)); w.w = cvt_pk_bf16(p1[2] + a1[2] * bf_lo(g.w), p1[3] + a1[3] * bf_hi(g.w));
-                    *(u32x4*)(O + off + bj * HALF) = w; } }
+        const float* xp = XI + (size_t)row0 * 4096 + col0;
+        f32x4 xin[3][4];
+#define EPI_LOAD(g) do { const float* p_ = xp + (size_t)(((g) >> 2) * HALF + ((g) & 3) * 16) * 4096; \
+            xin[(g) % 3][0] = *(const f32x4*)(p_); xin[(g) % 3][1] = *(const f32x4*)(p_ + 4); xin[(g) % 3][2] = *(const f32x4*)(p_ + HALF); xin[(g) % 3][3] = *(const f32x4*)(p_ + HALF + 4); } while (0)
+        EPI_LOAD(0); EPI_LOAD(1);
+#pragma unroll
+        for (int g = 0; g < 8; ++g) { const int ai = g >> 2, m = g & 3;
+            if (g + 2 < 8) EPI_LOAD(g + 2);
+            const int row = row0 + ai * HALF + m * 16; const size_t off = (size_t)row * 4096 + col0; float q = 0.f;
+#pragma unroll
+            for (int bj = 0; bj < 2; ++bj) { const f32x4 x0 = xin[g % 3][2 * bj] + acc[ai][bj][m][0], x1 = xin[g % 3][2 * bj + 1] + acc[ai][bj][m][1];
+#pragma unroll
+                for (int j = 0; j < 4; ++j) q += x0[j] * x0[j] + x1[j] * x1[j];
+                u32x4 w; w.x = cvt_pk_bf16(x0[0], x0[1]); w.y = cvt_pk_bf16(x0[2], x0[3]); w.z = cvt_pk_bf16(x1[0], x1[1]); w.w = cvt_pk_bf16(x1[2], x1[3]);
+                *(u32x4*)(XB + off + bj * HALF) = w; }
+            q += __shfl_xor(q, 16); q += __shfl_xor(q, 32);
+            if (fq == 0) unsafeAtomicAdd(rowss + row, q); }
+#undef EPI_LOAD
     }
 };
-template <bool WITH_B> struct EpiResid {
+struct EpiDown {
     static constexpr bool PERM = true, AFTER_DRAIN = false, PERMA = false;
-    const float* XI; float* XO; bf16_t* XB; const float* gain; float* rowss;
+    const bf16_t* XI; float* XO; float* rowss;
     __device__ __forceinline__ void operator()(const f32x4 (&acc)[2][2][4][2], const Unit& u, int wr, int wc, int fr, int fq) const {
         const int row0 = u.pm * BM + wr * 64 + fr, col0 = u.pn * BM + wc * 32 + 8 * fq;
-        f32x4 gv[2][2];
-        if (WITH_B) {
-#pragma unroll
-            for (int bj = 0; bj < 2; ++bj) { gv[bj][0] = *(const f32x4*)(gain + col0 + bj * HALF); gv[bj][1] = *(const f32x4*)(gain + col0 + bj * HALF + 4); } }
-#pragma unroll
-        for (int ai = 0; ai < 2; ++ai)
-#pragma unroll
-            for (int m = 0; m < 4; ++m) { const int row = row0 + ai * HALF + m * 16; const size_t off = (size_t)row * 4096 + col0; float q = 0.f;
-#pragma unroll
-                for (int bj = 0; bj < 2; ++bj) { const f32x4 x0 = *(const f32x4*)(XI + off + bj * HALF) + acc[ai][bj][m][0], x1 = *(const f32x4*)(XI + off + bj * HALF + 4) + acc[ai][bj][m][1];
-                    *(f32x4*)(XO + off + bj * HALF) = x0; *(f32x4*)(XO + off + bj * HALF + 4) = x1;
-#pragma unroll
-                    for (int j = 0; j < 4; ++j) q += x0[j] * x0[j] + x1[j] * x1[j];
-                    if (WITH_B) { const f32x4 y0 = x0 * gv[bj][0], y1 = x1 * gv[bj][1]; u32x4 w; w.x = cvt_pk_bf16(y0[0], y0[1]); w.y = cvt_pk_bf16(y0[2], y0[3]); w.z = cvt_pk_bf16(y1[0], y1[1]); w.w = cvt_pk_bf16(y1[2], y1[3]);
-                        *(u32x4*)(XB + off + bj * HALF) = w; } }
-                q += __shfl_xor(q, 16); q += __shfl_xor(q, 32);
-                if (fq == 0) unsafeAtomicAdd(rowss + row, q); }
+        const bf16_t* xp = XI + (size_t)row0 * 4096 + col0;
+        u32x4 xin[3][2];
+#define EPI_LOAD(g) do { const bf16_t* p_ = xp + (size_t)(((g) >> 2) * HALF + ((g) & 3) * 16) * 4096; xin[(g) % 3][0] = *(const u32x4*)(p_); xin[(g) % 3][1] = *(const u32x4*)(p_ + HALF); } while (0)
+        EPI_LOAD(0); EPI_LOAD(1);
+#pragma unroll
+        for (int g = 0; g < 8; ++g) { const int ai = g >> 2, m = g & 3;
+            if (g + 2 < 8) EPI_LOAD(g + 2);
+            const int row = row0 + ai * HALF + m * 16; const size_t off = (size_t)row * 4096 + col0; float q = 0.f;
+#pragma unroll
+            for (int bj = 0; bj < 2; ++bj) { const u32x4 r = xin[g % 3][bj]; const f32x4 a0 = acc[ai][bj][m][0], a1 = acc[ai][bj][m][1];
+                f32x4 x0, x1; x0[0] = bf_lo(r.x) + a0[0]; x0[1] = bf_hi(r.x) + a0[1]; x0[2] = bf_lo(r.y) + a0[2]; x0[3] = bf_hi(r.y) + a0[3];
+                x1[0] = bf_lo(r.z) + a1[0]; x1[1] = bf_hi(r.z) + a1[1]; x1[2] = bf_lo(r.w) + a1[2]; x1[3] = bf_hi(r.w) + a1[3];
+                *(f32x4*)(XO + off + bj * HALF) = x0; *(f32x4*)(XO + off + bj * HALF + 4) = x1;
+#pragma unroll
+                for (int j = 0; j < 4; ++j) q += x0[j] * x0[j] + x1[j] * x1[j]; }
+            q += __shfl_xor(q, 16); q += __shfl_xor(q, 32);
+            if (fq == 0) unsafeAtomicAdd(rowss + row, q); }
+#undef EPI_LOAD
     }
 };
 __device__ __forceinline__ float dpp_shr1(float old, float x) { return __int_as_float(__builtin_amdgcn_update_dpp(__float_as_int(old), __float_as_int(x), 0x111, 0xf, 0xf, false)); }
@@ -323,7 +352,101 @@
 #undef PG8_BAR
 #undef PG8_SCHED
 }
-}
+template <class Epi, class Sched>
+__device__ __forceinline__ void gemm_phase_dual(PG8_LAS unsigned char* lds, const Gemm g  , const bf16_t* A0, const bf16_t* Bt0, int K0, const Sched& S, const Epi& E) {
+    int tid = threadIdx.x; asm volatile("" : "+v"(tid));
+    const int wid = __builtin_amdgcn_readfirstlane(tid >> 6), lane = tid & 63, wr = wid >> 2, wc = wid & 3, fr = lane & 15, fq = lane >> 4;
+    const int K = g.K;
+    unsigned voffA[2], voffB[2];
+#pragma unroll
+    for (int i = 0; i < 2; ++i) { int R, C; stage_rc(tid * 16 + i * 8192, R, C); const int Rb = Epi::PERM ? ((R & ~31) + perm32(R & 31)) : R;
+        voffA[i] = (unsigned)(R * K + C) * 2u; voffB[i] = (unsigned)(Rb * K + C) * 2u; }
+    const size_t kstep = (size_t)(BK * 2);
+    const size_t hstep = (size_t)HALF * K * 2;
+    const size_t tstep = 2 * hstep;
+    const unsigned ldsw = (unsigned)wid * 1024u;
+    const int aoff = lds_byte(wr * 64 + fr, fq * 8), boff = lds_byte(wc * 32 + fr, fq * 8);
+#define PG8_SA(b, h) (((b) * 2 + (h)) * HTB)
+#define PG8_SB(b, h) ((4 + (b) * 2 + (h)) * HTB)
+#define PG8_STAGE(bufoff, gbase, voff) do { _Pragma("unroll") for (int _i = 0; _i < 2; ++_i) \
+        __builtin_amdgcn_global_load_lds((const unsigned*)((const char*)(gbase) + (voff)[_i]), (PG8_LAS unsigned*)(lds + (bufoff) + ldsw + _i * 8192), 16, 0, 0); } while (0)
+#define PG8_LDA(dst, b, h) do { _Pragma("unroll") for (int m = 0; m < 4; ++m) _Pragma("unroll") for (int k = 0; k < 2; ++k) dst[m][k] = *(const PG8_LAS bf16x8*)(lds + PG8_SA(b, h) + aoff + m * 2048 + k * 1024); } while (0)
+#define PG8_LDB(dst, b, h) do { _Pragma("unroll") for (int n = 0; n < 2; ++n) _Pragma("unroll") for (int k = 0; k < 2; ++k) dst[n][k] = *(const PG8_LAS bf16x8*)(lds + PG8_SB(b, h) + boff + n * 2048 + k * 1024); } while (0)
+#define PG8_MMA(ai, bj, At, Bt) do { __builtin_amdgcn_s_setprio(1); _Pragma("unroll") for (int m = 0; m < 4; ++m) _Pragma("unroll") for (int n = 0; n < 2; ++n) _Pragma("unroll") for (int k = 0; k < 2; ++k) \
+        acc[ai][bj][m][n] = __builtin_amdgcn_mfma_f32_16x16x32_bf16(Bt[n][k], At[m][k], acc[ai][bj][m][n], 0, 0, 0); __builtin_amdgcn_s_setprio(0); } while (0)
+#define PG8_WAIT_V(n) asm volatile("s_waitcnt vmcnt(" #n ")" ::: "memory")
+#define PG8_WAIT_L(n) asm volatile("s_waitcnt lgkmcnt(" #n ")" ::: "memory")
+#define PG8_BAR __builtin_amdgcn_s_barrier()
+#define PG8_SCHED __builtin_amdgcn_sched_barrier(0)
+    Unit cur, nxt; int ui = 0;
+    if (!S.next(0, cur)) return;
+    f32x4 acc[2][2][4][2];
+#pragma unroll
+    for (int a = 0; a < 2; ++a)
+#pragma unroll
+        for (int b = 0; b < 2; ++b)
+#pragma unroll
+            for (int m = 0; m < 4; ++m)
+#pragma unroll
+                for (int n = 0; n < 2; ++n) acc[a][b][m][n] = (f32x4){0.f, 0.f, 0.f, 0.f};
+    bf16x8 At[4][2], B0[2][2], B1[2][2];
+    const char* cA = (const char*)A0 + (size_t)cur.pm * tstep; const char* cB = (const char*)Bt0 + (size_t)cur.pn * tstep;
+    PG8_STAGE(PG8_SB(0, 0), cB, voffB); PG8_STAGE(PG8_SB(0, 1), cB + hstep, voffB); PG8_STAGE(PG8_SA(0, 0), cA, voffA); PG8_STAGE(PG8_SA(0, 1), cA + hstep, voffA);
+    if (wr == 1) PG8_BAR;
+    PG8_WAIT_V(2); PG8_BAR;
+    PG8_STAGE(PG8_SB(1, 0), cB + kstep, voffB); PG8_STAGE(PG8_SA(1, 0), cA + kstep, voffA); PG8_STAGE(PG8_SB(1, 1), cB + hstep + kstep, voffB);
+    PG8_WAIT_V(6); PG8_BAR;
+#define PG8_KLOOP(NT, CA, CB, NA, NB) for (int t = 0; t < (NT); t += 2) { \
+            const bool last = (t == (NT) - 2); \
+            const char* a1 = (CA) + (size_t)(t + 1) * kstep; \
+            const char* a2 = last ? (NA) : (CA) + (size_t)(t + 2) * kstep; const char* b2 = last ? (NB) : (CB) + (size_t)(t + 2) * kstep; \
+            const char* a3 = a2 + kstep; const char* b3 = b2 + kstep; \
+            PG8_LDB(B0, 0, 0); PG8_LDB(B1, 0, 1); PG8_SCHED; PG8_LDA(At, 0, 0); PG8_STAGE(PG8_SA(1, 1), a1 + hstep, voffA); \
+            PG8_WAIT_V(8); PG8_WAIT_L(0); PG8_BAR; PG8_MMA(0, 0, At, B0); PG8_MMA(0, 1, At, B1); PG8_BAR; PG8_SCHED; \
+            PG8_LDA(At, 0, 1); PG8_STAGE(PG8_SB(0, 0), b2, voffB); PG8_STAGE(PG8_SB(0, 1), b2 + hstep, voffB); PG8_STAGE(PG8_SA(0, 0), a2, voffA); \
+            PG8_WAIT_V(8); PG8_WAIT_L(0); PG8_BAR; PG8_MMA(1, 0, At, B0); PG8_MMA(1, 1, At, B1); PG8_BAR; PG8_SCHED; \
+            PG8_LDB(B0, 1, 0); PG8_LDB(B1, 1, 1); PG8_SCHED; PG8_LDA(At, 1, 0); PG8_STAGE(PG8_SA(0, 1), a2 + hstep, voffA); \
+            PG8_WAIT_V(8); PG8_WAIT_L(0); PG8_BAR; PG8_MMA(0, 0, At, B0); PG8_MMA(0, 1, At, B1); PG8_BAR; PG8_SCHED; \
+            PG8_LDA(At, 1, 1); PG8_STAGE(PG8_SB(1, 0), b3, voffB); PG8_STAGE(PG8_SB(1, 1), b3 + hstep, voffB); PG8_STAGE(PG8_SA(1, 0), a3, voffA); \
+            PG8_WAIT_V(8); PG8_WAIT_L(0); PG8_BAR; PG8_MMA(1, 0, At, B0); PG8_MMA(1, 1, At, B1); PG8_BAR; PG8_SCHED; }
+    const int nt0 = K0 / BK, nt1 = K / BK;
+    for (;;) {
+        const char* mA = (const char*)g.A + (size_t)cur.pm * tstep; const char* mB = (const char*)g.Bt + (size_t)cur.pn * tstep;
+        PG8_KLOOP(nt0, cA, cB, mA, mB)
+        E.mid(acc, cur, wr, wc, fr, fq);
+        const bool has_next = S.next(ui + 1, nxt);
+        const char* nA = has_next ? (const char*)A0 + (size_t)nxt.pm * tstep : mA; const char* nB = has_next ? (const char*)Bt0 + (size_t)nxt.pn * tstep : mB;
+        PG8_KLOOP(nt1, mA, mB, nA, nB)
+        if (wr == 0) PG8_BAR;
+        E(acc, cur, wr, wc, fr, fq);
+        if (!has_next) break;
+#pragma unroll
+        for (int a = 0; a < 2; ++a)
+#pragma unroll
+            for (int b = 0; b < 2; ++b)
+#pragma unroll
+                for (int m = 0; m < 4; ++m)
+#pragma unroll
+                    for (int n = 0; n < 2; ++n) acc[a][b][m][n] = (f32x4){0.f, 0.f, 0.f, 0.f};
+        cur = nxt; cA = nA; cB = nB; ++ui;
+        if (wr == 1) PG8_BAR;
+    }
+#undef PG8_KLOOP
+    PG8_WAIT_V(0);
+    PG8_BAR;
+#undef PG8_SA
+#undef PG8_SB
+#undef PG8_STAGE
+#undef PG8_LDA
+#undef PG8_LDB
+#undef PG8_MMA
+#undef PG8_WAIT_V
+#undef PG8_WAIT_L
+#undef PG8_BAR
+#undef PG8_SCHED
+}
+}
+
 
 #ifndef PG8_SP2
 #define PG8_SP2 true
@@ -343,12 +466,12 @@
 
 constexpr size_t MiB = 1u << 20;
 constexpr size_t WS_CTL = 0, CTL_ZERO_BYTES = 1 * MiB;
-constexpr size_t WS_WIN = 2 * MiB, WS_WUP = 162 * MiB, WS_WDN = 354 * MiB, WS_PA = 450 * MiB, WS_PB = 466 * MiB, WS_WOUT = 498 * MiB, WS_WA = 530 * MiB, WS_WX = 532 * MiB;
-constexpr size_t WS_H = 536 * MiB, WS_GU = 600 * MiB, WS_GV = 632 * MiB, WS_XR = 664 * MiB, WS_GYR = 728 * MiB, WS_SGA = 792 * MiB, WS_SGB = 856 * MiB;
-constexpr size_t WS_YA = 920 * MiB, WS_YB = 952 * MiB, WS_M1 = 1016 * MiB, WS_MRG = 1144 * MiB, WS_X1 = 1208 * MiB, WS_X1B = 1336 * MiB, WS_END = 1400 * MiB;
-constexpr size_t WS_HEAD = 536 * MiB, WS_TAIL = 544 * MiB;
-constexpr size_t WS_G = 920 * MiB;
-static_assert(WS_TAIL + (size_t)32 * 96 * 2 * 256 * 4 <= WS_GU && WS_G + (size_t)M * FFW * 2 <= WS_MRG, "overlay map");
+constexpr size_t WS_WIN = 2 * MiB, WS_WUP = 162 * MiB, WS_WDN = 354 * MiB, WS_PA = 450 * MiB, WS_PB = 482 * MiB, WS_WOUT = 514 * MiB, WS_WA = 546 * MiB, WS_WX = 548 * MiB;
+constexpr size_t WS_H = 552 * MiB, WS_GU = 616 * MiB, WS_GV = 648 * MiB, WS_XR = 680 * MiB, WS_GYR = 744 * MiB, WS_SGA = 808 * MiB, WS_SGB = 872 * MiB;
+constexpr size_t WS_YA = 936 * MiB  , WS_YB = 1000 * MiB, WS_MRG = 1064 * MiB, WS_X1B = 1128 * MiB, WS_END = 1192 * MiB;
+constexpr size_t WS_HEAD = 552 * MiB, WS_TAIL = 560 * MiB;
+constexpr size_t WS_G = 616 * MiB;
+static_assert(WS_TAIL + (size_t)32 * 96 * 2 * 256 * 4 <= WS_GU && WS_G + (size_t)M * FFW * 2 <= WS_SGA, "overlay map");
 constexpr int CW_TMO = 0;
 constexpr int CW_BAR = 4096;
 constexpr int CW_VSUM = 16384, CW_VSQ = CW_VSUM + M, CW_RSS2 = CW_VSQ + M, CW_RSS3 = CW_RSS2 + M, CW_DUMMY = CW_RSS3 + M;
@@ -436,13 +559,18 @@
     for (int o = 1; o < 64; o <<= 1) v += __shfl_xor(v, o);
     return v;
 }
-__device__ __forceinline__ void tr_tile(const float* __restrict__ W, int ldw, bf16* __restrict__ WT, int ldt, int k0, int n0, int dn0, LAS unsigned* scr, int lane) {
+__device__ __forceinline__ void tr_tile(const float* __restrict__ W, int ldw, bf16* __restrict__ WT, int ldt, int k0, int n0, int dn0, const float* __restrict__ gain, LAS unsigned* scr, int lane) {
     const int nl = (lane & 15) * 4, kq = lane >> 4;
     f32x4 v[16];
 #pragma unroll
     for (int i = 0; i < 8; ++i)
 #pragma unroll
         for (int h = 0; h < 2; ++h) v[2 * i + h] = *(const f32x4*)(W + (size_t)(k0 + 8 * i + 2 * kq + h) * ldw + n0 + nl);
+    if (gain) {
+#pragma unroll
+        for (int i = 0; i < 8; ++i)
+#pragma unroll
+            for (int h = 0; h < 2; ++h) v[2 * i + h] *= gain[k0 + 8 * i + 2 * kq + h]; }
 #pragma unroll
     for (int i = 0; i < 8; ++i)
 #pragma unroll
@@ -467,15 +595,15 @@
     constexpr int NT = T_IN + T_UP + T_DN + T_PA + T_PB + T_WO + 2 * T_G;
     for (int it = gw; it < NT; it += NGW) {
         int r = it;
-        if (r < T_IN) { const int nb = INC / 64; tr_tile(a.in[2], INC, (bf16*)(ws + WS_WIN), DM, 64 * (r / nb), 64 * (r % nb), 64 * (r % nb), scr, lane); continue; } r -= T_IN;
+        if (r < T_IN) { const int nb = INC / 64; tr_tile(a.in[2], INC, (bf16*)(ws + WS_WIN), DM, 64 * (r / nb), 64 * (r % nb), 64 * (r % nb), nullptr, scr, lane); continue; } r -= T_IN;
         if (r < T_UP) { const int nb = UPN / 64; const int n0 = 64 * (r % nb); const int ch = (n0 < FFW) ? n0 : n0 - FFW; const int dn0 = (ch >> 7) * 256 + (ch & 127) + ((n0 < FFW) ? 0 : 128);
-          tr_tile(a.in[18], UPN, (bf16*)(ws + WS_WUP), DM, 64 * (r / nb), n0, dn0, scr, lane); continue; } r -= T_UP;
-        if (r < T_DN) { const int nb = DM / 64; tr_tile(a.in[21], DM, (bf16*)(ws + WS_WDN), FFW, 64 * (r / nb), 64 * (r % nb), 64 * (r % nb), scr, lane); continue; } r -= T_DN;
-        if (r < T_PA) { const int nb = DM / 64; tr_tile(a.in[14], DM, (bf16*)(ws + WS_PA), SGW, 64 * (r / nb), 64 * (r % nb), 64 * (r % nb), scr, lane); continue; } r -= T_PA;
-        if (r < T_PB) { const int nb = DM / 64; tr_tile(a.in[15], DM, (bf16*)(ws + WS_PB), LW, 64 * (r / nb), 64 * (r % nb), 64 * (r % nb), scr, lane); continue; } r -= T_PB;
-        if (r < T_WO) { const int nb = DM / 64; tr_tile(a.in[16], DM, (bf16*)(ws + WS_WOUT), DM, 64 * (r / nb), 64 * (r % nb), 64 * (r % nb), scr, lane); continue; } r -= T_WO;
-        if (r < T_G) { const int hd = r >> 4, t = r & 15; tr_tile(a.in[9] + (size_t)hd * LHD * LHD, LHD, (bf16*)(ws + WS_WA) + (size_t)hd * LHD * LHD, LHD, 64 * (t >> 2), 64 * (t & 3), 64 * (t & 3), scr, lane); continue; } r -= T_G;
-        { const int hd = r >> 4, t = r & 15; tr_tile(a.in[11] + (size_t)hd * LHD * LHD, LHD, (bf16*)(ws + WS_WX) + (size_t)hd * LHD * LHD, LHD, 64 * (t >> 2), 64 * (t & 3), 64 * (t & 3), scr, lane); }
+          tr_tile(a.in[18], UPN, (bf16*)(ws + WS_WUP), DM, 64 * (r / nb), n0, dn0, a.in[17], scr, lane); continue; } r -= T_UP;
+        if (r < T_DN) { const int nb = DM / 64; tr_tile(a.in[21], DM, (bf16*)(ws + WS_WDN), FFW, 64 * (r / nb), 64 * (r % nb), 64 * (r % nb), nullptr, scr, lane); continue; } r -= T_DN;
+        if (r < T_PA) { const int nb = DM / 64; tr_tile(a.in[14], DM, (bf16*)(ws + WS_PA), LW  , 64 * (r / nb), 64 * (r % nb), 64 * (r % nb), nullptr, scr, lane); continue; } r -= T_PA;
+        if (r < T_PB) { const int nb = DM / 64; tr_tile(a.in[15], DM, (bf16*)(ws + WS_PB), LW, 64 * (r / nb), 64 * (r % nb), 64 * (r % nb), nullptr, scr, lane); continue; } r -= T_PB;
+        if (r < T_WO) { const int nb = DM / 64; tr_tile(a.in[16], DM, (bf16*)(ws + WS_WOUT), DM, 64 * (r / nb), 64 * (r % nb), 64 * (r % nb), nullptr, scr, lane); continue; } r -= T_WO;
+        if (r < T_G) { const int hd = r >> 4, t = r & 15; tr_tile(a.in[9] + (size_t)hd * LHD * LHD, LHD, (bf16*)(ws + WS_WA) + (size_t)hd * LHD * LHD, LHD, 64 * (t >> 2), 64 * (t & 3), 64 * (t & 3), nullptr, scr, lane); continue; } r -= T_G;
+        { const int hd = r >> 4, t = r & 15; tr_tile(a.in[11] + (size_t)hd * LHD * LHD, LHD, (bf16*)(ws + WS_WX) + (size_t)hd * LHD * LHD, LHD, 64 * (t >> 2), 64 * (t & 3), 64 * (t & 3), nullptr, scr, lane); }
     }
     const float* x = a.in[0]; const f32x4* gm = (const f32x4*)a.in[1] + lane; bf16* H = (bf16*)(ws + WS_H);
     for (int m = gw; m < M; m += NGW) {
@@ -538,9 +666,9 @@
 #pragma unroll
     for (int m = 0; m < 8; ++m) { const int t = 16 * m + fr; const float bs = a.in[6][g * CHUNK + t];
 #pragma unroll
-        for (int n = 0; n < 2; ++n) { const size_t off = (size_t)(R0 + t) * SGW + C0 + 32 * wave + 16 * n + 4 * fq; const u32x2 gu = *(const u32x2*)(GU + off);
+        for (int n = 0; n < 2; ++n) { const size_t off = (size_t)(R0 + t) * SGW + C0 + 32 * wave + 16 * n + 4 * fq, offy = (size_t)(R0 + t) * LW + C0 + 32 * wave + 16 * n + 4 * fq; const u32x2 gu = *(const u32x2*)(GU + off);
             u32x2 o; o.x = cvt_pk_bf16(bf_lo(gu.x) * (acc[m][n][0] + bs), bf_hi(gu.x) * (acc[m][n][1] + bs)); o.y = cvt_pk_bf16(bf_lo(gu.y) * (acc[m][n][2] + bs), bf_hi(gu.y) * (acc[m][n][3] + bs));
-            *(u32x2*)(YA + off) = o; } }
+            *(u32x2*)(YA + offy) = o; } }
     __syncthreads();
 }
 
@@ -698,28 +826,19 @@
     }
 
     if (IN(3)) {
-        { pg8::Gemm g{(const bf16*)(ws + WS_YA), (const bf16*)(ws + WS_PA), M, DM, SGW}; pg8::StaticOrder S; S.init(M, DM, G, bx);
-          pg8::EpiPA E{(const bf16*)(ws + WS_SGA), (float*)(ws + WS_M1)};
-          pg8::gemm_phase<pg8::EpiPA, pg8::StaticOrder, PG8_ALIGN, PG8_SP2>(lds, g, S, E); }
-        { pg8::Gemm g{(const bf16*)(ws + WS_YB), (const bf16*)(ws + WS_PB), M, DM, LW}; pg8::StaticOrder S; S.init(M, DM, G, bx);
-          pg8::EpiPB E{(const bf16*)(ws + WS_SGB), (const float*)(ws + WS_M1), (bf16*)(ws + WS_MRG)};
-          pg8::gemm_phase<pg8::EpiPB, pg8::StaticOrder, PG8_ALIGN, PG8_SP2>(lds, g, S, E); }
-        if (NREP(3) == 2) {
-        { pg8::Gemm g{(const bf16*)(ws + WS_YA), (const bf16*)(ws + WS_PA), M, DM, SGW}; pg8::StaticOrder S; S.init(M, DM, G, bx);
-          pg8::EpiPA E{(const bf16*)(ws + WS_SGA), (float*)(ws + WS_M1)};
-          pg8::gemm_phase<pg8::EpiPA, pg8::StaticOrder, PG8_ALIGN, PG8_SP2>(lds, g, S, E); }
-        { pg8::Gemm g{(const bf16*)(ws + WS_YB), (const bf16*)(ws + WS_PB), M, DM, LW}; pg8::StaticOrder S; S.init(M, DM, G, bx);
-          pg8::EpiPB E{(const bf16*)(ws + WS_SGB), (const float*)(ws + WS_M1), (bf16*)(ws + WS_MRG)};
-          pg8::gemm_phase<pg8::EpiPB, pg8::StaticOrder, PG8_ALIGN, PG8_SP2>(lds, g, S, E); }
-        }
+        pg8::Gemm g1{(const bf16*)(ws + WS_YB), (const bf16*)(ws + WS_PB), M, DM, LW};
+        pg8::StaticOrder S; S.init(M, DM, G, bx);
+        pg8::EpiMerge E{(const bf16*)(ws + WS_SGA), (const bf16*)(ws + WS_SGB), (bf16*)(ws + WS_MRG)};
+        pg8::gemm_phase_dual<pg8::EpiMerge, pg8::StaticOrder>(lds, g1, (const bf16*)(ws + WS_YA), (const bf16*)(ws + WS_PA), SGW, S, E);
+        if (NREP(3) == 2) pg8::gemm_phase_dual<pg8::EpiMerge, pg8::StaticOrder>(lds, g1, (const bf16*)(ws + WS_YA), (const bf16*)(ws + WS_PA), SGW, S, E);
         if (BOTH(3)) GRID_BAR();
     }
 
     if (IN(4)) {
         pg8::Gemm g{(const bf16*)(ws + WS_MRG), (const bf16*)(ws + WS_WOUT), M, DM, DM}; pg8::StaticOrder S; S.init(M, DM, G, bx);
-        pg8::EpiResid<true> E{args.in[0], (float*)(ws + WS_X1), (bf16*)(ws + WS_X1B), args.in[17], fctl + CW_RSS2};
-        pg8::gemm_phase<pg8::EpiResid<true>, pg8::StaticOrder, PG8_ALIGN, PG8_SP2>(lds, g, S, E);
-        if (NREP(4) == 2) { pg8::EpiResid<true> E2 = E; E2.rowss = fctl + CW_DUMMY; pg8::gemm_phase<pg8::EpiResid<true>, pg8::StaticOrder, PG8_ALIGN, PG8_SP2>(lds, g, S, E2); }
+        pg8::EpiOut E{args.in[0], (bf16*)(ws + WS_X1B), fctl + CW_RSS2};
+        pg8::gemm_phase<pg8::EpiOut, pg8::StaticOrder, PG8_ALIGN, PG8_SP2>(lds, g, S, E);
+        if (NREP(4) == 2) { pg8::EpiOut E2 = E; E2.rowss = fctl + CW_DUMMY; pg8::gemm_phase<pg8::EpiOut, pg8::StaticOrder, PG8_ALIGN, PG8_SP2>(lds, g, S, E2); }
         if (BOTH(4)) GRID_BAR();
     }
 
@@ -735,9 +854,9 @@
 
     if (IN(7)) {
         pg8::Gemm g{(const bf16*)(ws + WS_G), (const bf16*)(ws + WS_WDN), M, DM, FFW}; pg8::StaticOrder S; S.init(M, DM, G, bx);
-        pg8::EpiResid<false> E{(const float*)(ws + WS_X1), args.out, nullptr, nullptr, fctl + CW_RSS3};
-        pg8::gemm_phase<pg8::EpiResid<false>, pg8::StaticOrder, PG8_ALIGN, PG8_SP2>(lds, g, S, E);
-        if (NREP(7) == 2) { pg8::EpiResid<false> E2 = E; E2.rowss = fctl + CW_DUMMY; pg8::gemm_phase<pg8::EpiResid<false>, pg8::StaticOrder, PG8_ALIGN, PG8_SP2>(lds, g, S, E2); }
+        pg8::EpiDown E{(const bf16*)(ws + WS_X1B), args.out, fctl + CW_RSS3};
+        pg8::gemm_phase<pg8::EpiDown, pg8::StaticOrder, PG8_ALIGN, PG8_SP2>(lds, g, S, E);
+        if (NREP(7) == 2) { pg8::EpiDown E2 = E; E2.rowss = fctl + CW_DUMMY; pg8::gemm_phase<pg8::EpiDown, pg8::StaticOrder, PG8_ALIGN, PG8_SP2>(lds, g, S, E2); }
         if (BOTH(7)) GRID_BAR();
     }
 
```

Measured after the change: 4.132 ms. 2.7% less time.
